# Kernel tuning notes

Measured on AMD Instinct MI355X. Metric: run time of the kernel, lower is better.

The kernel has to match this reference:

```python
"""Hybrid decoder layer with parallel head groups (Hymba-style integration).

One trunk layer (DEPTH = 1) followed by a final RMSNorm.
  token-mixer sub-layer : RMSNorm -> ONE combined input projection whose columns are
      partitioned between two head groups:
        group A (8 heads x 64): sliding-window GQA (window 128, 2 KV heads), learned
            per-head attention sinks, T5 relative-position bias (shared table), banded blocks
        group B (4 heads): multi-head latent attention (DeepSeek-V3 style): low-rank
            compressed q and kv with RMSNorm on the latents, decoupled rotary key shared
            by all heads; dense causal, swept in 128-query blocks
      per-group RMSNorm (learned gains) -> concatenation -> ONE output projection -> residual add
  channel-mixer sub-layer : RMSNorm -> up-projection (gate|value) -> causal depthwise conv
      (width 3) over positions -> SiLU(gate) * value -> down-projection -> residual add
Inputs : x (BATCH, SEQ, D_MODEL) float32, positions (BATCH, SEQ) int32 and parameters.
Output : (BATCH, SEQ, D_MODEL).
"""
import math
import jax, jax.numpy as jnp
from jax import lax
import numpy as np

D_MODEL = 1024
BATCH = 2
SEQ = 16384
DEPTH = 1

A_HEADS = 8
A_KV_HEADS = 2
A_HEAD_DIM = 64
WINDOW = 128
BLK = WINDOW
A_WIDTH = A_HEADS * A_HEAD_DIM
NUM_BUCKETS = 32
T5_MAX_DIST = 128
B_HEADS = 4
Q_LORA = 256
KV_LORA = 128
NOPE_DIM = 128
ROPE_DIM = 64
V_DIM = 128
ROPE_THETA = 10000.0
QB = 128
B_WIDTH = B_HEADS * V_DIM
MIX_WIDTH = A_WIDTH + B_WIDTH
IN_SPLITS = (A_HEADS * A_HEAD_DIM, A_KV_HEADS * A_HEAD_DIM, A_KV_HEADS * A_HEAD_DIM,
             Q_LORA, KV_LORA, ROPE_DIM)
IN_COLS = sum(IN_SPLITS)
D_FF = 2816
CONV_W = 3
EPS = 1e-6
NEG = -1e30


def rmsnorm(x, g):
    xf = x.astype(jnp.float32)
    y = xf * lax.rsqrt(jnp.mean(xf * xf, axis=-1, keepdims=True) + EPS)
    return (y * g.astype(jnp.float32)).astype(x.dtype)


def t5_bucket(dist):
    """Unidirectional T5 bucket of a non-negative distance q - k."""
    max_exact = NUM_BUCKETS // 2
    n = jnp.maximum(dist, 0)
    large = max_exact + (jnp.log(jnp.maximum(n, 1).astype(jnp.float32) / max_exact)
                         / math.log(T5_MAX_DIST / max_exact)
                         * (NUM_BUCKETS - max_exact)).astype(jnp.int32)
    large = jnp.minimum(large, NUM_BUCKETS - 1)
    return jnp.where(n < max_exact, n, large)


def rope(x, ang):
    """Half-split rotary embedding; x (..., ROPE_DIM), ang broadcastable to (..., ROPE_DIM//2)."""
    half = x.shape[-1] // 2
    x1, x2 = x[..., :half].astype(jnp.float32), x[..., half:].astype(jnp.float32)
    c, s = jnp.cos(ang), jnp.sin(ang)
    return jnp.concatenate([x1 * c - x2 * s, x1 * s + x2 * c], axis=-1).astype(x.dtype)


def sliding_window_attention(q, k, v, sinks, bias_table):
    """q (B,S,HQ,dh), k/v (B,S,HKV,dh); causal window WINDOW, per-head sinks, T5 bias."""
    b, s, hq, dh = q.shape
    hkv = k.shape[2]
    g = hq // hkv
    nb = s // BLK
    qb = q.reshape(b, nb, BLK, hkv, g, dh)
    kb = k.reshape(b, nb, BLK, hkv, dh)
    vb = v.reshape(b, nb, BLK, hkv, dh)
    pad = jnp.zeros_like(kb[:, :1])
    kk = jnp.concatenate([jnp.concatenate([pad, kb[:, :-1]], axis=1), kb], axis=2)
    vv = jnp.concatenate([jnp.concatenate([pad, vb[:, :-1]], axis=1), vb], axis=2)
    scores = jnp.einsum('bnqhgd,bnkhd->bnhgqk', qb, kk).astype(jnp.float32) * (dh ** -0.5)
    q_idx = BLK + jnp.arange(BLK)
    k_idx = jnp.arange(2 * BLK)
    dist = q_idx[:, None] - k_idx[None, :]
    in_window = (dist >= 0) & (dist < WINDOW)
    not_pad = (jnp.arange(nb)[:, None, None] > 0) | (k_idx >= BLK)[None, None, :]
    mask = in_window[None] & not_pad
    bias = bias_table[t5_bucket(dist)].astype(jnp.float32)
    bias = jnp.transpose(bias, (2, 0, 1)).reshape(hkv, g, BLK, 2 * BLK)
    scores = jnp.where(mask[None, :, None, None], scores + bias, NEG)
    sink = sinks.astype(jnp.float32).reshape(1, 1, hkv, g, 1, 1)
    m = jnp.maximum(jnp.max(scores, axis=-1, keepdims=True), sink)
    p = jnp.exp(scores - m)
    denom = jnp.sum(p, axis=-1, keepdims=True) + jnp.exp(sink - m)
    out = jnp.einsum('bnhgqk,bnkhd->bnqhgd', (p / denom).astype(v.dtype), vv)
    return out.reshape(b, s, hq * dh)


def dense_causal_attention(q, k, v):
    """q/k (B,S,H,dqk), v (B,S,H,dv); exact causal softmax attention, 128-query blocks."""
    b, s, h, dqk = q.shape
    dv = v.shape[-1]
    nb = s // QB
    scale = dqk ** -0.5
    k_pos = jnp.arange(s)

    def block(n):
        qs = lax.dynamic_slice_in_dim(q, n * QB, QB, axis=1)
        sc = jnp.einsum('bqhd,bkhd->bhqk', qs, k).astype(jnp.float32) * scale
        causal = (n * QB + jnp.arange(QB))[:, None] >= k_pos[None, :]
        p = jax.nn.softmax(jnp.where(causal, sc, NEG), axis=-1)
        return jnp.einsum('bhqk,bkhd->bqhd', p.astype(v.dtype), v)

    out = lax.map(block, jnp.arange(nb))
    return jnp.transpose(out, (1, 0, 2, 3, 4)).reshape(b, s, h * dv)


def causal_dwconv(u, w, bias):
    """u (B,S,C), w (CONV_W,C), bias (C): y[t] = sum_j w[j] * u[t - (CONV_W-1) + j] + bias."""
    s = u.shape[1]
    up = jnp.pad(u, ((0, 0), (CONV_W - 1, 0), (0, 0)))
    return sum(up[:, j:j + s] * w[j] for j in range(CONV_W)) + bias


def setup_inputs(seed: int = 0) -> dict:
    key = jax.random.key(seed)
    ks = jax.random.split(key, 20)
    f32 = jnp.float32

    def w(k, shape, fan_in):
        return jax.random.normal(k, shape, f32) * fan_in ** -0.5

    def gain(k, shape):
        return 1.0 + 0.05 * jax.random.normal(k, shape, f32)

    x = jax.random.normal(ks[0], (BATCH, SEQ, D_MODEL), f32)
    offsets = jax.random.randint(ks[1], (BATCH, 1), 0, 4096, dtype=jnp.int32)
    positions = offsets + jnp.arange(SEQ, dtype=jnp.int32)[None, :]
    return {
        "x": x,
        "positions": positions,
        "rel_bias_table": 0.5 * jax.random.normal(ks[2], (NUM_BUCKETS, A_HEADS), f32),
        "attn_norm_g": gain(ks[3], (DEPTH, D_MODEL)),
        "w_in": w(ks[4], (DEPTH, D_MODEL, IN_COLS), D_MODEL),
        "sinks": 0.5 * jax.random.normal(ks[5], (DEPTH, A_HEADS), f32),
        "q_norm_g": gain(ks[6], (DEPTH, Q_LORA)),
        "w_q_b": w(ks[7], (DEPTH, Q_LORA, B_HEADS * (NOPE_DIM + ROPE_DIM)), Q_LORA),
        "kv_norm_g": gain(ks[8], (DEPTH, KV_LORA)),
        "w_kv_b": w(ks[9], (DEPTH, KV_LORA, B_HEADS * (NOPE_DIM + V_DIM)), KV_LORA),
        "a_out_norm_g": gain(ks[10], (DEPTH, A_WIDTH)),
        "b_out_norm_g": gain(ks[11], (DEPTH, B_WIDTH)),
        "w_out": w(ks[12], (DEPTH, MIX_WIDTH, D_MODEL), MIX_WIDTH),
        "ffn_norm_g": gain(ks[13], (DEPTH, D_MODEL)),
        "w_up": w(ks[14], (DEPTH, D_MODEL, 2 * D_FF), D_MODEL),
        "conv_w": w(ks[15], (DEPTH, CONV_W, 2 * D_FF), CONV_W),
        "conv_b": 0.01 * jax.random.normal(ks[16], (DEPTH, 2 * D_FF), f32),
        "w_down": w(ks[17], (DEPTH, D_FF, D_MODEL), D_FF),
        "final_norm_g": gain(ks[18], (D_MODEL,)),
    }


def reference(x, positions, rel_bias_table, attn_norm_g, w_in, sinks, q_norm_g, w_q_b,
              kv_norm_g, w_kv_b, a_out_norm_g, b_out_norm_g, w_out, ffn_norm_g, w_up,
              conv_w, conv_b, w_down, final_norm_g):
    b, s, _ = x.shape
    inv_freq = ROPE_THETA ** (-jnp.arange(0, ROPE_DIM, 2, dtype=jnp.float32) / ROPE_DIM)
    ang = positions.astype(jnp.float32)[..., None] * inv_freq
    cuts = np.cumsum(IN_SPLITS)[:-1].tolist()

    for l in range(DEPTH):
        h = rmsnorm(x, attn_norm_g[l])
        proj = h @ w_in[l]
        qa, ka, va, c_q, c_kv, k_pe = jnp.split(proj, cuts, axis=-1)

        qa = qa.reshape(b, s, A_HEADS, A_HEAD_DIM)
        ka = ka.reshape(b, s, A_KV_HEADS, A_HEAD_DIM)
        va = va.reshape(b, s, A_KV_HEADS, A_HEAD_DIM)
        out_a = sliding_window_attention(qa, ka, va, sinks[l], rel_bias_table)

        qb = (rmsnorm(c_q, q_norm_g[l]) @ w_q_b[l]).reshape(b, s, B_HEADS, NOPE_DIM + ROPE_DIM)
        q_nope, q_pe = qb[..., :NOPE_DIM], qb[..., NOPE_DIM:]
        q_pe = rope(q_pe, ang[:, :, None, :])
        kv = (rmsnorm(c_kv, kv_norm_g[l]) @ w_kv_b[l]).reshape(b, s, B_HEADS, NOPE_DIM + V_DIM)
        k_nope, vb = kv[..., :NOPE_DIM], kv[..., NOPE_DIM:]
        k_pe = jnp.broadcast_to(rope(k_pe, ang)[:, :, None, :], (b, s, B_HEADS, ROPE_DIM))
        qm = jnp.concatenate([q_nope, q_pe], axis=-1)
        km = jnp.concatenate([k_nope, k_pe], axis=-1)
        out_b = dense_causal_attention(qm, km, vb)

        mixed = jnp.concatenate([rmsnorm(out_a, a_out_norm_g[l]),
                                 rmsnorm(out_b, b_out_norm_g[l])], axis=-1)
        x = x + mixed @ w_out[l]

        h = rmsnorm(x, ffn_norm_g[l])
        u = causal_dwconv(h @ w_up[l], conv_w[l], conv_b[l])
        gate, val = u[..., :D_FF], u[..., D_FF:]
        x = x + (jax.nn.silu(gate) * val) @ w_down[l]

    return rmsnorm(x, final_norm_g)
```

## Files before the change

### kernel.hip

```cpp
#include <hip/hip_runtime.h>
#include <hip/hip_cooperative_groups.h>
#include <cstdio>
#include <cstdint>
namespace cg = cooperative_groups;

namespace pg8 {
#define PG8_LAS __attribute__((address_space(3)))
typedef unsigned short bf16_t;
typedef short bf16x8 __attribute__((ext_vector_type(8)));
typedef float f32x4 __attribute__((ext_vector_type(4)));
typedef unsigned u32x4 __attribute__((ext_vector_type(4)));
constexpr int BM = 256, BK = 64, HALF = 128, HTB = HALF * BK * 2  , STAGE_BYTES = 8 * HTB, NXCD = 8, WGM = 8;

__host__ __device__ __forceinline__ int lds_byte(int r, int c) { const int st = (r >> 4) * 2 + (c >> 5), rr = r & 15, cc = c & 31, ob = rr * 64 + cc * 2; return st * 1024 + (ob ^ (((ob >> 9) & 1) << 5)); }
__host__ __device__ __forceinline__ void stage_rc(int b, int& R, int& C) { const int st = b / 1024, sb = b % 1024, swz = sb ^ (((sb >> 9) & 1) << 5); R = (st >> 1) * 16 + swz / 64; C = (st & 1) * 32 + (swz % 64) / 2; }
__host__ __device__ __forceinline__ int perm32(int rho) { const int n = rho >> 4, i = rho & 15; return 8 * (i >> 2) + 4 * n + (i & 3); }

struct Unit { int pm, pn; };
struct Gemm { const bf16_t* A; const bf16_t* Bt; int M, N, K; };

struct StaticOrder {
    int nM, nN, nwg, G, c;
    __host__ __device__ void init(int M, int N, int G_, int c_) { nM = M / BM; nN = N / BM; nwg = nM * nN; G = G_; c = c_; }
    __host__ __device__ bool next(int i, Unit& u) const {
        const long L = (long)i * G + c; if (L >= nwg) return false;
        int wgid = (int)L; { const int q = nwg / NXCD, r = nwg % NXCD, xcd = wgid % NXCD, off = wgid / NXCD; wgid = (xcd < r ? xcd * (q + 1) : r * (q + 1) + (xcd - r) * q) + off; }
        const int nig = WGM * nN, gid = wgid / nig, fm = gid * WGM, gsz = (nM - fm) < WGM ? (nM - fm) : WGM;
        u.pm = fm + ((wgid % nig) % gsz); u.pn = (wgid % nig) / gsz; return true;
    }
    __device__ __forceinline__ void a_ready(const Unit&) const {}
    __device__ __forceinline__ void done(const Unit&) const {}
};


typedef unsigned u32x2 __attribute__((ext_vector_type(2)));
__device__ __forceinline__ unsigned cvt_pk_bf16(float lo, float hi) { unsigned r; asm volatile("v_cvt_pk_bf16_f32 %0, %1, %2" : "=v"(r) : "v"(lo), "v"(hi)); return r; }
__device__ __forceinline__ u32x4 pack8(f32x4 a, f32x4 b) { u32x4 w; w.x = cvt_pk_bf16(a[0], a[1]); w.y = cvt_pk_bf16(a[2], a[3]); w.z = cvt_pk_bf16(b[0], b[1]); w.w = cvt_pk_bf16(b[2], b[3]); return w; }
__device__ __forceinline__ u32x2 pack4(f32x4 a) { u32x2 w; w.x = cvt_pk_bf16(a[0], a[1]); w.y = cvt_pk_bf16(a[2], a[3]); return w; }
__device__ __forceinline__ float dot4(f32x4 a) { return (a[0] * a[0] + a[1] * a[1]) + (a[2] * a[2] + a[3] * a[3]); }
__device__ __forceinline__ float red_fq(float s) { s += __shfl_xor(s, 16); s += __shfl_xor(s, 32); return s; }

constexpr float RMS_EPS = 1e-6f;
constexpr float LOG2E = 1.4426950408889634f;
constexpr float C_A = 0.125f * LOG2E;
constexpr float C_B = 0.07216878364870322f * LOG2E;

struct EpiInProj {
    static constexpr bool PERM = true, AFTER_DRAIN = false;
    bf16_t *QA, *KA, *VA, *CQ, *CKV, *KB; float *ssq_q, *ssq_kv; const float* cs;
    __device__ __forceinline__ void operator()(const f32x4 (&acc)[2][2][4][2], const Unit& u, int wr, int wc, int fr, int fq) const {
        const int row0 = u.pm * BM + wr * 64 + fr, cw = wc * 32 + 8 * fq, pn = u.pn;
#pragma unroll
        for (int ai = 0; ai < 2; ++ai)
#pragma unroll
            for (int m = 0; m < 4; ++m) {
                const unsigned row = (unsigned)(row0 + ai * HALF + m * 16);
                if (pn < 2) {
#pragma unroll
                    for (int bj = 0; bj < 2; ++bj) *(u32x4*)(QA + row * 512 + pn * 256 + bj * HALF + cw) = pack8(acc[ai][bj][m][0] * C_A, acc[ai][bj][m][1] * C_A);
                } else if (pn == 2) {
                    *(u32x4*)(KA + row * 128 + cw) = pack8(acc[ai][0][m][0], acc[ai][0][m][1]);
                    *(u32x4*)(VA + row * 128 + cw) = pack8(acc[ai][1][m][0], acc[ai][1][m][1]);
                } else if (pn == 3) {
                    float s = 0.f;
#pragma unroll
                    for (int bj = 0; bj < 2; ++bj) { const f32x4 v0 = acc[ai][bj][m][0], v1 = acc[ai][bj][m][1]; s += dot4(v0) + dot4(v1);
                        *(u32x4*)(CQ + row * 256 + bj * HALF + cw) = pack8(v0, v1); }
                    s = red_fq(s); if (fq == 0) atomicAdd(ssq_q + row, s);
                } else {
                    { const f32x4 v0 = acc[ai][0][m][0], v1 = acc[ai][0][m][1]; float s = dot4(v0) + dot4(v1);
                      *(u32x4*)(CKV + row * 128 + cw) = pack8(v0, v1); s = red_fq(s); if (fq == 0) atomicAdd(ssq_kv + row, s); }
                    if (wc < 2) {
                        const int d = 4 * (4 * wc + fq); const f32x4 x1 = acc[ai][1][m][0], x2 = acc[ai][1][m][1];
                        const f32x4 c = *(const f32x4*)(cs + row * 64 + d), sn = *(const f32x4*)(cs + row * 64 + 32 + d);
                        const u32x2 y1 = pack4(x1 * c - x2 * sn), y2 = pack4(x1 * sn + x2 * c);
#pragma unroll
                        for (int h = 0; h < 4; ++h) { *(u32x2*)(KB + row * 768 + 192 * h + 128 + d) = y1; *(u32x2*)(KB + row * 768 + 192 * h + 160 + d) = y2; }
                    }
                }
                asm volatile("" ::: "memory");
            }
    }
};
struct EpiQB {
    static constexpr bool PERM = true, AFTER_DRAIN = false;
    bf16_t* QB; const float* ssq_q; const float* cs;
    __device__ __forceinline__ void operator()(const f32x4 (&acc)[2][2][4][2], const Unit& u, int wr, int wc, int fr, int fq) const {
        const int row0 = u.pm * BM + wr * 64 + fr, cw = wc * 32 + 8 * fq, pn = u.pn;
#pragma unroll
        for (int ai = 0; ai < 2; ++ai)
#pragma unroll
            for (int m = 0; m < 4; ++m) {
                const unsigned row = (unsigned)(row0 + ai * HALF + m * 16);
                const float rs = __builtin_amdgcn_rsqf(ssq_q[row] * (1.0f / 256.0f) + RMS_EPS) * C_B;
                if (pn < 2) {
#pragma unroll
                    for (int bj = 0; bj < 2; ++bj) *(u32x4*)(QB + row * 768 + 192 * (2 * pn + bj) + cw) = pack8(acc[ai][bj][m][0] * rs, acc[ai][bj][m][1] * rs);
                } else {
                    const int d = 4 * (4 * (wc & 1) + fq);
                    const f32x4 c = *(const f32x4*)(cs + row * 64 + d), sn = *(const f32x4*)(cs + row * 64 + 32 + d);
#pragma unroll
                    for (int bj = 0; bj < 2; ++bj) { const int h = 2 * bj + (wc >> 1); const f32x4 x1 = acc[ai][bj][m][0] * rs, x2 = acc[ai][bj][m][1] * rs;
                        *(u32x2*)(QB + row * 768 + 192 * h + 128 + d) = pack4(x1 * c - x2 * sn); *(u32x2*)(QB + row * 768 + 192 * h + 160 + d) = pack4(x1 * sn + x2 * c); }
                }
                asm volatile("" ::: "memory");
            }
    }
};
struct EpiKVB {
    static constexpr bool PERM = true, AFTER_DRAIN = false;
    bf16_t *KB, *VB; const float* ssq_kv;
    __device__ __forceinline__ void operator()(const f32x4 (&acc)[2][2][4][2], const Unit& u, int wr, int wc, int fr, int fq) const {
        const int row0 = u.pm * BM + wr * 64 + fr, cw = wc * 32 + 8 * fq, h = u.pn;
#pragma unroll
        for (int ai = 0; ai < 2; ++ai)
#pragma unroll
            for (int m = 0; m < 4; ++m) {
                const unsigned row = (unsigned)(row0 + ai * HALF + m * 16);
                const float rs = __builtin_amdgcn_rsqf(ssq_kv[row] * (1.0f / 128.0f) + RMS_EPS);
                *(u32x4*)(KB + row * 768 + 192 * h + cw) = pack8(acc[ai][0][m][0] * rs, acc[ai][0][m][1] * rs);
                *(u32x4*)(VB + row * 512 + 128 * h + cw) = pack8(acc[ai][1][m][0] * rs, acc[ai][1][m][1] * rs);
                asm volatile("" ::: "memory");
            }
    }
};
struct EpiOut {
    static constexpr bool PERM = false, AFTER_DRAIN = false;
    const float* x; float* X1; bf16_t* HB; float* ssq;
    __device__ __forceinline__ void operator()(const f32x4 (&acc)[2][2][4][2], const Unit& u, int wr, int wc, int fr, int fq) const {
        const int row0 = u.pm * BM + wr * 64 + fr, col0 = u.pn * BM + wc * 32 + 4 * fq;
#pragma unroll
        for (int ai = 0; ai < 2; ++ai)
#pragma unroll
            for (int m = 0; m < 4; ++m) {
                const unsigned row = (unsigned)(row0 + ai * HALF + m * 16); const unsigned off = row * 1024u + (unsigned)col0; float s = 0.f;
#pragma unroll
                for (int bj = 0; bj < 2; ++bj)
#pragma unroll
                    for (int n = 0; n < 2; ++n) { const unsigned o = off + (unsigned)(bj * HALF + n * 16); const f32x4 v = *(const f32x4*)(x + o) + acc[ai][bj][m][n];
                        *(f32x4*)(X1 + o) = v; *(u32x2*)(HB + o) = pack4(v); s += dot4(v); }
                s = red_fq(s); if (fq == 0) atomicAdd(ssq + row, s);
                asm volatile("" ::: "memory");
            }
    }
};
struct EpiUp {
    static constexpr bool PERM = true, AFTER_DRAIN = false;
    bf16_t* U; const float* ssq;
    __device__ __forceinline__ void operator()(const f32x4 (&acc)[2][2][4][2], const Unit& u, int wr, int wc, int fr, int fq) const {
        const int row0 = u.pm * BM + wr * 64 + fr, cw = u.pn * BM + wc * 32 + 8 * fq;
#pragma unroll
        for (int ai = 0; ai < 2; ++ai)
#pragma unroll
            for (int m = 0; m < 4; ++m) {
                const unsigned row = (unsigned)(row0 + ai * HALF + m * 16);
                const float rs = __builtin_amdgcn_rsqf(ssq[row] * (1.0f / 1024.0f) + RMS_EPS);
#pragma unroll
                for (int bj = 0; bj < 2; ++bj) *(u32x4*)(U + row * 5632 + bj * HALF + cw) = pack8(acc[ai][bj][m][0] * rs, acc[ai][bj][m][1] * rs);
                asm volatile("" ::: "memory");
            }
    }
};
struct EpiDown {
    static constexpr bool PERM = false, AFTER_DRAIN = false;
    float* X; float* ssq;
    __device__ __forceinline__ void operator()(const f32x4 (&acc)[2][2][4][2], const Unit& u, int wr, int wc, int fr, int fq) const {
        const int row0 = u.pm * BM + wr * 64 + fr, col0 = u.pn * BM + wc * 32 + 4 * fq;
#pragma unroll
        for (int ai = 0; ai < 2; ++ai)
#pragma unroll
            for (int m = 0; m < 4; ++m) {
                const unsigned row = (unsigned)(row0 + ai * HALF + m * 16); const unsigned off = row * 1024u + (unsigned)col0; float s = 0.f;
#pragma unroll
                for (int bj = 0; bj < 2; ++bj)
#pragma unroll
                    for (int n = 0; n < 2; ++n) { const unsigned o = off + (unsigned)(bj * HALF + n * 16); const f32x4 v = *(const f32x4*)(X + o) + acc[ai][bj][m][n];
                        *(f32x4*)(X + o) = v; s += dot4(v); }
                s = red_fq(s); if (fq == 0) atomicAdd(ssq + row, s);
                asm volatile("" ::: "memory");
            }
    }
};

template <class Epi, class Sched, bool ALIGN_EPI = false, bool SP2 = false>
__device__ __forceinline__ void gemm_phase(PG8_LAS unsigned char* lds, const Gemm g, const Sched& S, const Epi& E, const int wid) {
    int lane_v; asm volatile("v_mbcnt_lo_u32_b32 %0, -1, 0\n\tv_mbcnt_hi_u32_b32 %0, -1, %0" : "=v"(lane_v));
    const int lane = lane_v, tid = wid * 64 + lane, wr = wid >> 2, wc = wid & 3, fr = lane & 15, fq = lane >> 4;
    int K_o = g.K; asm volatile("" : "+s"(K_o));
    const int K = K_o, nt = K / BK;
    unsigned voffA[2], voffB[2];
#pragma unroll
    for (int i = 0; i < 2; ++i) { int R, C; stage_rc(tid * 16 + i * 8192, R, C); const int Rb = Epi::PERM ? ((R & ~31) + perm32(R & 31)) : R;
        voffA[i] = (unsigned)(R * K + C) * 2u; voffB[i] = (unsigned)(Rb * K + C) * 2u; }
    const size_t kstep = (size_t)(BK * 2);
    const size_t hstep = (size_t)HALF * K * 2;
    const size_t tstep = 2 * hstep;
    const unsigned ldsw = (unsigned)wid * 1024u;
    const int aoff = lds_byte(wr * 64 + fr, fq * 8), boff = lds_byte(wc * 32 + fr, fq * 8);
#define PG8_SA(b, h) (((b) * 2 + (h)) * HTB)
#define PG8_SB(b, h) ((4 + (b) * 2 + (h)) * HTB)
#define PG8_STAGE(bufoff, gbase, voff) do { _Pragma("unroll") for (int _i = 0; _i < 2; ++_i) \
        __builtin_amdgcn_global_load_lds((const unsigned*)((const char*)(gbase) + (voff)[_i]), (PG8_LAS unsigned*)(lds + (bufoff) + ldsw + _i * 8192), 16, 0, 0); } while (0)
#define PG8_LDA(dst, b, h) do { _Pragma("unroll") for (int m = 0; m < 4; ++m) _Pragma("unroll") for (int k = 0; k < 2; ++k) dst[m][k] = *(const PG8_LAS bf16x8*)(lds + PG8_SA(b, h) + aoff + m * 2048 + k * 1024); } while (0)
#define PG8_LDB(dst, b, h) do { _Pragma("unroll") for (int n = 0; n < 2; ++n) _Pragma("unroll") for (int k = 0; k < 2; ++k) dst[n][k] = *(const PG8_LAS bf16x8*)(lds + PG8_SB(b, h) + boff + n * 2048 + k * 1024); } while (0)
#define PG8_MMA(ai, bj, At, Bt) do { __builtin_amdgcn_s_setprio(1); _Pragma("unroll") for (int m = 0; m < 4; ++m) _Pragma("unroll") for (int n = 0; n < 2; ++n) _Pragma("unroll") for (int k = 0; k < 2; ++k) \
        acc[ai][bj][m][n] = __builtin_amdgcn_mfma_f32_16x16x32_bf16(Bt[n][k], At[m][k], acc[ai][bj][m][n], 0, 0, 0); __builtin_amdgcn_s_setprio(0); } while (0)
#define PG8_WAIT_V(n) asm volatile("s_waitcnt vmcnt(" #n ")" ::: "memory")
#define PG8_WAIT_L(n) asm volatile("s_waitcnt lgkmcnt(" #n ")" ::: "memory")
#define PG8_BAR __builtin_amdgcn_s_barrier()
#define PG8_SCHED __builtin_amdgcn_sched_barrier(0)
    Unit cur, nxt; int ui = 0;
    if (!S.next(0, cur)) return;
    f32x4 acc[2][2][4][2];
#pragma unroll
    for (int a = 0; a < 2; ++a)
#pragma unroll
        for (int b = 0; b < 2; ++b)
#pragma unroll
            for (int m = 0; m < 4; ++m)
#pragma unroll
                for (int n = 0; n < 2; ++n) acc[a][b][m][n] = (f32x4){0.f, 0.f, 0.f, 0.f};
    bf16x8 At[4][2], B0[2][2], B1[2][2];
    const char* cA = (const char*)g.A + (size_t)cur.pm * tstep; const char* cB = (const char*)g.Bt + (size_t)cur.pn * tstep;
    S.a_ready(cur);
    if constexpr (SP2) {
        PG8_STAGE(PG8_SB(0, 0), cB, voffB); PG8_STAGE(PG8_SB(0, 1), cB + hstep, voffB); PG8_STAGE(PG8_SA(0, 0), cA, voffA); PG8_STAGE(PG8_SA(0, 1), cA + hstep, voffA);
        if (wr == 1) PG8_BAR;
        PG8_WAIT_V(2); PG8_BAR;
        PG8_STAGE(PG8_SB(1, 0), cB + kstep, voffB); PG8_STAGE(PG8_SA(1, 0), cA + kstep, voffA); PG8_STAGE(PG8_SB(1, 1), cB + hstep + kstep, voffB);
        PG8_WAIT_V(6); PG8_BAR;
    } else {
        PG8_STAGE(PG8_SB(0, 0), cB, voffB); PG8_STAGE(PG8_SA(0, 0), cA, voffA); PG8_STAGE(PG8_SB(0, 1), cB + hstep, voffB); PG8_STAGE(PG8_SA(0, 1), cA + hstep, voffA);
        if (wr == 1) PG8_BAR;
        PG8_WAIT_V(4); PG8_BAR;
        PG8_STAGE(PG8_SB(1, 0), cB + kstep, voffB); PG8_STAGE(PG8_SA(1, 0), cA + kstep, voffA); PG8_STAGE(PG8_SB(1, 1), cB + hstep + kstep, voffB);
        PG8_WAIT_V(6); PG8_BAR;
    }
    for (;;) {
        const bool has_next = S.next(ui + 1, nxt);
        const char* nA = has_next ? (const char*)g.A + (size_t)nxt.pm * tstep : cA; const char* nB = has_next ? (const char*)g.Bt + (size_t)nxt.pn * tstep : cB;
        for (int t = 0; t < nt; t += 2) {
            const bool last = (t == nt - 2);
            const char* a1 = cA + (size_t)(t + 1) * kstep;
            const char* a2 = last ? nA : cA + (size_t)(t + 2) * kstep; const char* b2 = last ? nB : cB + (size_t)(t + 2) * kstep;
            const char* a3 = a2 + kstep; const char* b3 = b2 + kstep;
            if (last && has_next) S.a_ready(nxt);
            if constexpr (SP2) {
            PG8_LDB(B0, 0, 0); PG8_LDB(B1, 0, 1); PG8_SCHED; PG8_LDA(At, 0, 0); PG8_STAGE(PG8_SA(1, 1), a1 + hstep, voffA);
            PG8_WAIT_V(8); PG8_WAIT_L(0); PG8_BAR; PG8_MMA(0, 0, At, B0); PG8_MMA(0, 1, At, B1); PG8_BAR; PG8_SCHED;
            PG8_LDA(At, 0, 1); PG8_STAGE(PG8_SB(0, 0), b2, voffB); PG8_STAGE(PG8_SB(0, 1), b2 + hstep, voffB); PG8_STAGE(PG8_SA(0, 0), a2, voffA);
            PG8_WAIT_V(8); PG8_WAIT_L(0); PG8_BAR; PG8_MMA(1, 0, At, B0); PG8_MMA(1, 1, At, B1); PG8_BAR; PG8_SCHED;
            PG8_LDB(B0, 1, 0); PG8_LDB(B1, 1, 1); PG8_SCHED; PG8_LDA(At, 1, 0); PG8_STAGE(PG8_SA(0, 1), a2 + hstep, voffA);
            PG8_WAIT_V(8); PG8_WAIT_L(0); PG8_BAR; PG8_MMA(0, 0, At, B0); PG8_MMA(0, 1, At, B1); PG8_BAR; PG8_SCHED;
            PG8_LDA(At, 1, 1); PG8_STAGE(PG8_SB(1, 0), b3, voffB); PG8_STAGE(PG8_SB(1, 1), b3 + hstep, voffB); PG8_STAGE(PG8_SA(1, 0), a3, voffA);
            PG8_WAIT_V(8); PG8_WAIT_L(0); PG8_BAR; PG8_MMA(1, 0, At, B0); PG8_MMA(1, 1, At, B1); PG8_BAR; PG8_SCHED;
            } else {
            PG8_LDB(B0, 0, 0); PG8_SCHED; PG8_LDA(At, 0, 0); PG8_STAGE(PG8_SA(1, 1), a1 + hstep, voffA);
            PG8_WAIT_L(8); PG8_BAR; PG8_WAIT_L(0); PG8_MMA(0, 0, At, B0); PG8_BAR; PG8_SCHED;
            PG8_LDB(B1, 0, 1); PG8_STAGE(PG8_SB(0, 0), b2, voffB);
            PG8_BAR; PG8_WAIT_L(0); PG8_MMA(0, 1, At, B1); PG8_BAR;
            PG8_LDA(At, 0, 1); PG8_STAGE(PG8_SA(0, 0), a2, voffA);
            PG8_BAR; PG8_WAIT_L(0); PG8_MMA(1, 0, At, B0); PG8_BAR; PG8_SCHED;
            PG8_STAGE(PG8_SB(0, 1), b2 + hstep, voffB);
            PG8_WAIT_V(6); PG8_BAR; PG8_MMA(1, 1, At, B1); PG8_BAR;
            PG8_LDB(B0, 1, 0); PG8_SCHED; PG8_LDA(At, 1, 0); PG8_STAGE(PG8_SA(0, 1), a2 + hstep, voffA);
            PG8_WAIT_L(8); PG8_BAR; PG8_WAIT_L(0); PG8_MMA(0, 0, At, B0); PG8_BAR; PG8_SCHED;
            PG8_LDB(B1, 1, 1); PG8_STAGE(PG8_SB(1, 0), b3, voffB);
            PG8_BAR; PG8_WAIT_L(0); PG8_MMA(0, 1, At, B1); PG8_BAR;
            PG8_LDA(At, 1, 1); PG8_STAGE(PG8_SA(1, 0), a3, voffA);
            PG8_BAR; PG8_WAIT_L(0); PG8_MMA(1, 0, At, B0); PG8_BAR; PG8_SCHED;
            PG8_STAGE(PG8_SB(1, 1), b3 + hstep, voffB);
            PG8_WAIT_V(6); PG8_BAR; PG8_MMA(1, 1, At, B1); PG8_BAR;
            }
        }
        if constexpr (ALIGN_EPI) { if (wr == 0) PG8_BAR; }
        if constexpr (!Epi::AFTER_DRAIN) { E(acc, cur, wr, wc, fr, fq); S.done(cur); }
        if (!has_next) break;
#pragma unroll
        for (int a = 0; a < 2; ++a)
#pragma unroll
            for (int b = 0; b < 2; ++b)
#pragma unroll
                for (int m = 0; m < 4; ++m)
#pragma unroll
                    for (int n = 0; n < 2; ++n) acc[a][b][m][n] = (f32x4){0.f, 0.f, 0.f, 0.f};
        cur = nxt; cA = nA; cB = nB; ++ui;
        if constexpr (ALIGN_EPI) { if (wr == 1) PG8_BAR; }
    }
    PG8_WAIT_V(0);
    if constexpr (!ALIGN_EPI) { if (wr == 0) PG8_BAR; }
    PG8_BAR;
    if constexpr (Epi::AFTER_DRAIN) { E.fused(acc, cur, wr, wc, fr, fq, lds, wid, lane); S.done(cur); }
#undef PG8_SA
#undef PG8_SB
#undef PG8_STAGE
#undef PG8_LDA
#undef PG8_LDB
#undef PG8_MMA
#undef PG8_WAIT_V
#undef PG8_WAIT_L
#undef PG8_BAR
#undef PG8_SCHED
}
}

namespace att {
typedef unsigned short bf16_t;
typedef short bf16x8 __attribute__((ext_vector_type(8)));
typedef short s16x4 __attribute__((ext_vector_type(4)));
typedef float f32x16 __attribute__((ext_vector_type(16)));
typedef float f32x4 __attribute__((ext_vector_type(4)));
typedef unsigned u32x4 __attribute__((ext_vector_type(4)));
constexpr int NW = 8, QBLK = 32, KVBLK = 64, QB = NW * QBLK;
constexpr float THRL = 8.f;
#define SBAR() __builtin_amdgcn_sched_barrier(0)
__device__ __forceinline__ int crow(int r, int hi) { return (r & 3) + 8 * (r >> 2) + 4 * hi; }
__device__ __forceinline__ unsigned cvtpk(float lo, float hi) { unsigned r; asm volatile("v_cvt_pk_bf16_f32 %0, %1, %2" : "=v"(r) : "v"(lo), "v"(hi)); return r; }
__device__ __forceinline__ int v_rd_base(int lane) { return ((lane & 3) << 3) | (((lane >> 2) & 3) << 6) | (((lane >> 4) & 1) << 5) | (((lane >> 5) & 1) << 8); }
__device__ __forceinline__ void mask_tile(f32x16& p0, f32x16& p1, int dq, unsigned W) {
    const float NEG = -__builtin_inff();
#pragma unroll
    for (int r = 0; r < 16; ++r) { const int c = (r & 3) + 8 * (r >> 2);
        if ((unsigned)(dq - c) >= W) p0[r] = NEG;
        if ((unsigned)(dq - c - 32) >= W) p1[r] = NEG; }
}
__device__ __forceinline__ void bias_tile(f32x16& p0, f32x16& p1, int dq, const float* tb) {
#pragma unroll
    for (int r = 0; r < 16; ++r) { const int c = (r & 3) + 8 * (r >> 2);
        p0[r] += tb[(dq - c) & 255];
        p1[r] += tb[(dq - c - 32) & 255]; }
}
__device__ __forceinline__ void partialSM(f32x16& p0, f32x16& p1, float& m_reg, float& mn, float& alpha) {
    float pmax = p0[0];
#pragma unroll
    for (int r = 1; r < 16; ++r) pmax = fmaxf(pmax, p0[r]);
#pragma unroll
    for (int r = 0; r < 16; ++r) pmax = fmaxf(pmax, p1[r]);
    { auto rr = __builtin_amdgcn_permlane32_swap(__float_as_uint(pmax), __float_as_uint(pmax), false, false);
      pmax = fmaxf(__uint_as_float(rr[0]), __uint_as_float(rr[1])); }
    if (__builtin_expect(__all((pmax - m_reg) <= THRL), 1)) { mn = m_reg; alpha = 1.f; }
    else { mn = fmaxf(m_reg, pmax); alpha = __builtin_amdgcn_exp2f(m_reg - mn); m_reg = mn; }
#pragma unroll
    for (int r = 0; r < 16; ++r) p0[r] -= mn;
#pragma unroll
    for (int r = 0; r < 16; ++r) p1[r] -= mn;
#pragma unroll
    for (int r = 0; r < 16; ++r) p0[r] = __builtin_amdgcn_exp2f(p0[r]);
}
__device__ __forceinline__ void finishSM(f32x16& p0, f32x16& p1, float alpha, float& l_reg, bf16x8& pa0, bf16x8& pa1, bf16x8& pa2, bf16x8& pa3) {
#pragma unroll
    for (int r = 0; r < 16; ++r) p1[r] = __builtin_amdgcn_exp2f(p1[r]);
    float ps = 0;
#pragma unroll
    for (int r = 0; r < 16; ++r) ps += p0[r];
#pragma unroll
    for (int r = 0; r < 16; ++r) ps += p1[r];
    { auto rr = __builtin_amdgcn_permlane32_swap(__float_as_uint(ps), __float_as_uint(ps), false, false);
      ps = __uint_as_float(rr[0]) + __uint_as_float(rr[1]); }
    l_reg = l_reg * alpha + ps;
#define PK4(P, B_, OUT) do { unsigned a0 = cvtpk(P[B_+0], P[B_+1]), a1 = cvtpk(P[B_+2], P[B_+3]);                          \
        unsigned b0 = cvtpk(P[B_+4], P[B_+5]), b1 = cvtpk(P[B_+6], P[B_+7]);                                             \
        auto r0 = __builtin_amdgcn_permlane32_swap(a0, b0, false, false); auto r1 = __builtin_amdgcn_permlane32_swap(a1, b1, false, false); \
        u32x4 w = {r0[0], r1[0], r0[1], r1[1]}; OUT = *reinterpret_cast<bf16x8*>(&w); } while (0)
    PK4(p0, 0, pa0); PK4(p0, 8, pa1); PK4(p1, 0, pa2); PK4(p1, 8, pa3);
#undef PK4
}

template <int DQK, int DV, int LDQ, int LDK, int LDV, int LDO, bool SWA, int NQR>
struct Body {
    static constexpr int KROW = DQK * 2, SHM_K = KVBLK * KROW, SHM_V = KVBLK * DV * 2, NCB = DV / 32, KS_STR = 2 * NCB * 512, HF_STR = NCB * 512;
    static constexpr int ND = DQK / 16, NKP = (DQK == 192) ? 3 : 1, NVP = DV / 64, NDV = DV / 32;
    static constexpr int OFF_V = 0, OFF_K = 2 * SHM_V, OFF_WS = OFF_K + 2 * SHM_K, OFF_TBL = OFF_WS + NW * 64 * 4, OFF_QL = OFF_TBL + 2048, NQL_LDS = DQK / 16 - NQR, QL_WAVE = QBLK * NQL_LDS * 32, LDS_BYTES = OFF_QL + NW * QL_WAVE;
    static constexpr bool SK = SWA;
    static_assert((DQK == 192 || DQK == 64) && (DV == 128 || DV == 64), "geometry");
    struct Ref { const bf16_t* Q; const bf16_t* K; const bf16_t* V; bf16_t* O; int P0; const float* bias; float sink; };
    struct Seam { bf16x8 qr[NQR]; bf16x8 st_k[NKP]; bf16x8 st_v[NVP]; };

    static __device__ __forceinline__ int kswz(int row, int colB) { return row * KROW + (colB ^ ((row & 7) << 4)); }
    static __device__ __forceinline__ int v_st(int k, int c) { const int kk = (k & ~0xC) | ((k & 4) << 1) | ((k & 8) >> 1); return ((kk >> 3) * NCB + (c >> 5)) * 512 + ((kk & 7) * 32 + (c & 31)) * 2; }
    static __device__ __forceinline__ void kpiece(int tid, int p, int& row, int& col) {
        if (DQK == 192) { if (p < 2) { row = (tid >> 4) + 32 * p; col = (tid & 15) * 8; } else { row = tid >> 3; col = 128 + (tid & 7) * 8; } }
        else { row = tid >> 3; col = (tid & 7) * 8; }
    }
    static __device__ __forceinline__ void vpiece(int tid, int p, int& row, int& col) {
        if (DV == 128) { row = (tid >> 4) + 32 * p; col = (tid & 15) * 8; } else { row = tid >> 3; col = (tid & 7) * 8; }
    }
    static __device__ __forceinline__ int swa_jlo(int P0, int W) { const int lowk = P0 - W + 1; return lowk > 0 ? lowk / KVBLK : 0; }

    template <int KB>
    static __device__ __forceinline__ void qkt(f32x16& p0, f32x16& p1, const char* K_lds, int r32, int hi, const bf16x8* qr, const char* qlw, bool act) {
        if (SK && !act) { const float NEG = -__builtin_inff();
#pragma unroll
            for (int r = 0; r < 16; ++r) { p0[r] = NEG; p1[r] = NEG; } return; }
        p0 = f32x16{}; p1 = f32x16{};
        const char* kb[4];
#pragma unroll
        for (int dd = 0; dd < 4; ++dd) kb[dd] = K_lds + KB * SHM_K + kswz(r32, (dd * 16 + hi * 8) * 2);
#pragma unroll
        for (int d0 = 0; d0 < ND; ++d0) { const char* a = kb[d0 & 3] + (d0 >> 2) * 128;
            if (ND > 8 && (d0 & 3) == 0 && d0 > 0) SBAR();
            bf16x8 b0 = *reinterpret_cast<const bf16x8*>(a);
            bf16x8 b1 = *reinterpret_cast<const bf16x8*>(a + 32 * KROW);
            bf16x8 qf;
            if (d0 < NQR) qf = qr[d0 < NQR ? d0 : 0]; else qf = *reinterpret_cast<const bf16x8*>(qlw + (((2 * (d0 - NQR) + hi) * 16) ^ ((r32 & 7) << 4)));
            p0 = __builtin_amdgcn_mfma_f32_32x32x16_bf16(b0, qf, p0, 0, 0, 0);
            p1 = __builtin_amdgcn_mfma_f32_32x32x16_bf16(b1, qf, p1, 0, 0, 0); }
    }
    template <int VB>
    static __device__ __forceinline__ void pv_tile(f32x16* o, int vb0, bf16x8 pa0, bf16x8 pa1, bf16x8 pa2, bf16x8 pa3, bool act) {
        if (SK && !act) return;
#define TRRD(dst, off) asm volatile("ds_read_b64_tr_b16 %0, %1 offset:%2" : "=&v"(dst) : "v"(vb0), "i"(off) : "memory")
#define PV_D0(d0) do { s16x4 l0, l1, l2, l3, h0, h1, h2, h3; constexpr int b_ = VB * SHM_V + (d0) * 512; \
        TRRD(l0, b_); TRRD(h0, b_ + HF_STR); TRRD(l1, b_ + KS_STR); TRRD(h1, b_ + KS_STR + HF_STR); TRRD(l2, b_ + 2 * KS_STR); TRRD(h2, b_ + 2 * KS_STR + HF_STR); TRRD(l3, b_ + 3 * KS_STR); TRRD(h3, b_ + 3 * KS_STR + HF_STR); \
        asm volatile("s_waitcnt lgkmcnt(0)" ::: "memory"); SBAR(); \
        o[d0] = __builtin_amdgcn_mfma_f32_32x32x16_bf16(pa0, (bf16x8){l0[0], l0[1], l0[2], l0[3], h0[0], h0[1], h0[2], h0[3]}, o[d0], 0, 0, 0);   \
        o[d0] = __builtin_amdgcn_mfma_f32_32x32x16_bf16(pa1, (bf16x8){l1[0], l1[1], l1[2], l1[3], h1[0], h1[1], h1[2], h1[3]}, o[d0], 0, 0, 0);   \
        o[d0] = __builtin_amdgcn_mfma_f32_32x32x16_bf16(pa2, (bf16x8){l2[0], l2[1], l2[2], l2[3], h2[0], h2[1], h2[2], h2[3]}, o[d0], 0, 0, 0);   \
        o[d0] = __builtin_amdgcn_mfma_f32_32x32x16_bf16(pa3, (bf16x8){l3[0], l3[1], l3[2], l3[3], h3[0], h3[1], h3[2], h3[3]}, o[d0], 0, 0, 0); } while (0)
        PV_D0(0); PV_D0(1); if constexpr (NDV == 4) { PV_D0(2); PV_D0(3); }
#undef PV_D0
#undef TRRD
    }

#define VMW() asm volatile("s_waitcnt vmcnt(0)" ::: "memory")
#define VMWN(n) asm volatile("s_waitcnt vmcnt(%0)" :: "i"(n) : "memory")
#define SLOAD_H(Kp, Vp, k0) do { \
        _Pragma("unroll") for (int p_ = 0; p_ < NVP; ++p_) { int rr_, cc_; vpiece(tid, p_, rr_, cc_); S.st_v[p_] = *reinterpret_cast<const bf16x8*>((Vp) + (unsigned)(((k0) + rr_) * LDV + cc_)); } \
        _Pragma("unroll") for (int p_ = 0; p_ < NKP; ++p_) { int rr_, cc_; kpiece(tid, p_, rr_, cc_); S.st_k[p_] = *reinterpret_cast<const bf16x8*>((Kp) + (unsigned)(((k0) + rr_) * LDK + cc_)); } } while (0)
#define SWRITE_HK(bf) do { _Pragma("unroll") for (int p_ = 0; p_ < NKP; ++p_) { int rr_, cc_; kpiece(tid, p_, rr_, cc_); *(bf16x8*)(K_lds + (bf) * SHM_K + kswz(rr_, cc_ * 2)) = S.st_k[p_]; } } while (0)
#define SWRITE_HV(bf) do { _Pragma("unroll") for (int p_ = 0; p_ < NVP; ++p_) { int rr_, cc_; vpiece(tid, p_, rr_, cc_); *(bf16x8*)(V_lds + (bf) * SHM_V + v_st(rr_, cc_)) = S.st_v[p_]; } } while (0)
#define SWRITE_H(bf) do { SWRITE_HV(bf); SWRITE_HK(bf); } while (0)
#define QLOAD(ref) do { _Pragma("unroll") for (int d0 = 0; d0 < NQR; ++d0) S.qr[d0] = *reinterpret_cast<const bf16x8*>((ref).Q + (size_t)(wid * QBLK + r32) * LDQ + d0 * 16 + hi * 8); } while (0)
#define QLDS_FILL(ref) do { if constexpr (NQL_LDS > 0) { bf16x8 t_[NQL_LDS]; \
        _Pragma("unroll") for (int e_ = 0; e_ < NQL_LDS; ++e_) t_[e_] = *reinterpret_cast<const bf16x8*>((ref).Q + (size_t)(wid * QBLK + r32) * LDQ + (NQR + e_) * 16 + hi * 8); \
        _Pragma("unroll") for (int e_ = 0; e_ < NQL_LDS; ++e_) *(bf16x8*)(lds + OFF_QL + wid * QL_WAVE + r32 * (NQL_LDS * 32) + (((2 * e_ + hi) * 16) ^ ((r32 & 7) << 4))) = t_[e_]; \
        asm volatile("s_waitcnt lgkmcnt(0)" ::: "memory"); } } while (0)

    static __device__ __forceinline__ void block(const Ref& cur, int skv, int W, char* lds, const int wid) {
        int lane_v; asm volatile("v_mbcnt_lo_u32_b32 %0, -1, 0\n\tv_mbcnt_hi_u32_b32 %0, -1, %0" : "=v"(lane_v));
        const int lane = lane_v, tid = wid * 64 + lane, r32 = lane & 31, hi = lane >> 5;
        Seam S;
        const int j_lo = swa_jlo(cur.P0, W);
        int j_hi = (cur.P0 + QB - 1) / KVBLK + 1; if (j_hi > skv / KVBLK) j_hi = skv / KVBLK;
        const int NT = j_hi - j_lo;
        const int qlo = cur.P0 + wid * QBLK, qm = qlo + r32 - 4 * hi;
        char* V_lds = lds + OFF_V; char* K_lds = lds + OFF_K;
        float* ws = (float*)(lds + OFF_WS) + wid * 64; float* li_l = ws, * al_l = ws + 32;
        const float* tb = (const float*)(lds + OFF_TBL);
        const char* qlw = lds + OFF_QL + wid * QL_WAVE + r32 * (NQL_LDS * 32);
        float m_reg = SWA ? cur.sink : -1e30f, l_reg = SWA ? 1.f : 0.f; f32x16 o[NDV];
#pragma unroll
        for (int d_ = 0; d_ < NDV; ++d_) o[d_] = f32x16{};
        const int vb0 = (int)(uintptr_t)V_lds + v_rd_base(lane);
        const bf16_t* Kh = cur.K; const bf16_t* Vh = cur.V;
#define KBASE(t) ((j_lo + (t)) * KVBLK)
#define ACT(t) (KBASE(t) <= qlo + QBLK - 1 && KBASE(t) + KVBLK - 1 >= qlo - W + 1)
        QLOAD(cur); QLDS_FILL(cur);
        if (SWA) { if (tid < 256) ((float*)(lds + OFF_TBL))[tid] = tid < 128 ? cur.bias[tid] : 0.f; }
        SLOAD_H(Kh, Vh, KBASE(0)); VMW(); SWRITE_H(0);
        __syncthreads();
        for (int t = 0; t < NT; ++t) {
            const int bo = t & 1;
            f32x16 p0, p1; float mn, alpha; bf16x8 pa0, pa1, pa2, pa3;
            const bool act = ACT(t);
            if (t + 1 < NT) { SLOAD_H(Kh, Vh, KBASE(t + 1)); }
            SBAR();
            if (bo == 0) qkt<0>(p0, p1, K_lds, r32, hi, S.qr, qlw, act); else qkt<1>(p0, p1, K_lds, r32, hi, S.qr, qlw, act);
            { const int kb_ = KBASE(t);
              if (!SK || act) { if (SWA) bias_tile(p0, p1, qm - kb_, tb);
                  if (kb_ + KVBLK - 1 > qlo || kb_ <= qlo + QBLK - 1 - W) mask_tile(p0, p1, qm - kb_, (unsigned)W); } }
            partialSM(p0, p1, m_reg, mn, alpha);
            if (__any(alpha < 1.f)) { if (hi == 0) al_l[r32] = alpha; asm volatile("s_waitcnt lgkmcnt(0)" ::: "memory");
#pragma unroll
                for (int d_ = 0; d_ < NDV; ++d_)
#pragma unroll
                    for (int r = 0; r < 16; ++r) o[d_][r] *= al_l[crow(r, hi)]; }
            finishSM(p0, p1, alpha, l_reg, pa0, pa1, pa2, pa3); SBAR();
            if (bo == 0) pv_tile<0>(o, vb0, pa0, pa1, pa2, pa3, act); else pv_tile<1>(o, vb0, pa0, pa1, pa2, pa3, act);
            SBAR();
            if (t + 1 < NT) { VMW(); if (bo == 0) { SWRITE_H(1); } else { SWRITE_H(0); } }
            __syncthreads();
        }
        if (hi == 0) li_l[r32] = l_reg; asm volatile("s_waitcnt lgkmcnt(0)" ::: "memory");
        float rli[16];
#pragma unroll
        for (int r = 0; r < 16; ++r) rli[r] = __builtin_amdgcn_rcpf(li_l[crow(r, hi)]);
        bf16_t* Ow = cur.O + (size_t)(wid * QBLK) * LDO;
#pragma unroll
        for (int r = 0; r < 16; ++r) { const int orow = crow(r, hi);
#pragma unroll
            for (int d0 = 0; d0 < NDV; ++d0) { const float v = o[d0][r] * rli[r];
                const float vn = __shfl_xor(v, 1);
                if ((r32 & 1) == 0) *(unsigned*)(Ow + (size_t)orow * LDO + d0 * 32 + r32) = cvtpk(v, vn); } }
        __syncthreads();
#undef KBASE
#undef ACT
    }
#undef VMW
#undef VMWN
#undef SLOAD_H
#undef SWRITE_HK
#undef SWRITE_HV
#undef SWRITE_H
#undef QLOAD
#undef QLDS_FILL
};
#undef SBAR
}

constexpr int NWAVES = 8;
constexpr int BATCH = 2, SEQ = 16384, DM = 1024, MTOK = BATCH * SEQ;
constexpr int IN_COLS = 1216, IN_N = 1280, QB_N = 768, KVB_N = 1024, QL = 256, KVL = 128, DFF = 2816, UP_N = 5632;
constexpr float LOG2E_F = 1.4426950408889634f;
#ifndef MLA_NQR
#define MLA_NQR 8
#endif

constexpr size_t MiB = 1u << 20;
constexpr size_t WS_CTL = 0, CTL_ZERO_BYTES = 1 * MiB;
constexpr size_t WS_BIAS = 1 * MiB;
constexpr size_t WS_WIN = 2 * MiB, WS_WQB = 5 * MiB, WS_WKVB = 6 * MiB, WS_WOUT = 7 * MiB, WS_WUP = 9 * MiB, WS_WDOWN = 20 * MiB;
constexpr size_t WS_CS = 26 * MiB;
constexpr size_t WS_H0 = 34 * MiB;
constexpr size_t WS_QA = 98 * MiB, WS_KA = 130 * MiB, WS_VA = 138 * MiB, WS_CQ = 146 * MiB, WS_CKV = 162 * MiB, WS_QB = 170 * MiB, WS_KB = 218 * MiB, WS_VB = 266 * MiB, WS_MIX = 298 * MiB;
constexpr size_t WS_ACT = 98 * MiB;
constexpr size_t WS_U = 274 * MiB;
constexpr size_t WS_END = 450 * MiB;

constexpr int RING_BYTES = 131072, LDS_BYTES = 147456;

#define GAS __attribute__((address_space(1)))
#define LAS __attribute__((address_space(3)))
typedef unsigned short bf16;
typedef unsigned v4u __attribute__((ext_vector_type(4)));
typedef unsigned v2u __attribute__((ext_vector_type(2)));
typedef float f32x4 __attribute__((ext_vector_type(4)));
#define LDS_WAIT() asm volatile("s_waitcnt lgkmcnt(0)" ::: "memory")
__device__ __forceinline__ unsigned f2bf(float f) { unsigned u = __builtin_bit_cast(unsigned, f); return (u + 0x7fffu + ((u >> 16) & 1u)) >> 16; }
__device__ __forceinline__ unsigned pk2(float lo, float hi) { return f2bf(lo) | (f2bf(hi) << 16); }
__device__ __forceinline__ float bf2f(unsigned short b) { return __builtin_bit_cast(float, (unsigned)b << 16); }
__device__ __forceinline__ float wave_sum(float v) {
#pragma unroll
    for (int o = 1; o < 64; o <<= 1) v += __shfl_xor(v, o);
    return v;
}

typedef GAS unsigned gu32;
#define RLX_AGENT __ATOMIC_RELAXED, __HIP_MEMORY_SCOPE_AGENT
constexpr size_t WS_BAR = 768 * 1024;
constexpr int MISC_OFF = 147456 - 64;
#define XB_TMO      128
#define XB_XCNT(j)  (256  + 64 * (j))
#define XB_XSUB(j)  (1280 + 64 * (j))
#define XB_XGEN(j)  (2304 + 64 * (j))
#define XB_TOP      3328
#define XB_TOPGEN   3392
#define XCD_BAR_WORDS 3456
#define XB_SPIN_CAP (1u << 18)

__device__ __forceinline__ unsigned xb_ld(unsigned* p)              { return __hip_atomic_load(p, __ATOMIC_RELAXED, __HIP_MEMORY_SCOPE_AGENT); }
__device__ __forceinline__ unsigned xb_add(unsigned* p, unsigned v) { return __hip_atomic_fetch_add(p, v, __ATOMIC_RELAXED, __HIP_MEMORY_SCOPE_AGENT); }
__device__ __forceinline__ unsigned xb_xcc_id() { return (unsigned)__builtin_amdgcn_s_getreg((3 << 11) | 20) & 0xFu; }
#define XB_SPIN(cond, bar) do { unsigned _sp = 0; while (cond) { __builtin_amdgcn_s_sleep(1); \
    if ((++_sp & 255u) == 0u) { if (xb_ld(&(bar)[XB_TMO])) break; if (_sp > XB_SPIN_CAP) { atomicAdd(&(bar)[XB_TMO], 1u); break; } } } } while (0)

struct XcdBarrier {
    unsigned* bar; unsigned x;
    volatile LAS unsigned* st;
};

__device__ __forceinline__ XcdBarrier xcd_barrier_post(unsigned* bar, volatile LAS unsigned* st, bool leader) {
    XcdBarrier b; b.bar = bar; b.x = xb_xcc_id(); b.st = st;
    if (leader) (void)xb_add(&bar[XB_XCNT(b.x)], 1u);
    return b;
}
__device__ __forceinline__ void xcd_barrier_complete(unsigned* bar, unsigned x, unsigned& nloc, unsigned& nx) {
    const unsigned G = gridDim.x * gridDim.y * gridDim.z;
    unsigned sum, cnt, mine, sp = 0u;
    for (;;) {
        sum = 0u; cnt = 0u; mine = 0u;
#pragma unroll
        for (unsigned j = 0; j < 16; ++j) { const unsigned c = xb_ld(&bar[XB_XCNT(j)]); sum += c; cnt += (c > 0u) ? 1u : 0u; mine = (j == x) ? c : mine; }
        if (sum == G) break;
        __builtin_amdgcn_s_sleep(1);
        if ((++sp & 255u) == 0u) { if (xb_ld(&bar[XB_TMO])) break; if (sp > XB_SPIN_CAP) { atomicAdd(&bar[XB_TMO], 1u); break; } }
    }
    nloc = mine > 0u ? mine : 1u; nx = cnt > 0u ? cnt : 1u;
}

__device__ __forceinline__ void xcd_barrier(const XcdBarrier& b, bool leader) {
    asm volatile("s_waitcnt vmcnt(0)" ::: "memory");
    __syncthreads();
    if (leader) {
        unsigned* bar = b.bar;
        __builtin_amdgcn_s_waitcnt(0);
        unsigned nloc = b.st[0], nx = b.st[1];
        if (nloc == 0u) { xcd_barrier_complete(bar, b.x, nloc, nx); b.st[0] = nloc; b.st[1] = nx; }
        const unsigned old = xb_add(&bar[XB_XSUB(b.x)], 1u);
        const unsigned gen = old / nloc;
        if (old + 1u == (gen + 1u) * nloc) {
            __builtin_amdgcn_fence(__ATOMIC_RELEASE, "agent");
            asm volatile("s_waitcnt vmcnt(0)" ::: "memory");
            const unsigned og = xb_add(&bar[XB_TOP], 1u);
            const unsigned tg = og / nx;
            if (og + 1u == (tg + 1u) * nx) xb_add(&bar[XB_TOPGEN], 1u);
            else XB_SPIN(xb_ld(&bar[XB_TOPGEN]) == tg, bar);
            __builtin_amdgcn_fence(__ATOMIC_ACQUIRE, "agent");
            xb_add(&bar[XB_XGEN(b.x)], 1u);
            asm volatile("s_waitcnt vmcnt(0)" ::: "memory");
        } else {
            XB_SPIN(xb_ld(&bar[XB_XGEN(b.x)]) == gen, bar);
            __builtin_amdgcn_fence(__ATOMIC_ACQUIRE, "agent");
            asm volatile("s_waitcnt vmcnt(0)" ::: "memory");
        }
    }
    __syncthreads();
}

struct Args { const float* in[19]; const int* pos; float* out; unsigned char* ws; };

__device__ __forceinline__ int dst_row(int mode, int n) {
    if (mode == 1) {
        if (n < 1152) return n; const int e = n - 1152, d = e & 31, hf = e >> 5; return 1152 + 8 * (d >> 2) + 4 * hf + (d & 3);
    } else if (mode == 2) {
        const int h = n / 192, e = n - h * 192; if (e < 128) return 128 * h + e; const int ee = e - 128, d = ee & 31, hf = ee >> 5; return 512 + 64 * h + 8 * (d >> 2) + 4 * hf + (d & 3);
    } else if (mode == 3) {
        if (n < DFF) return 256 * (n >> 7) + (n & 127); const int v = n - DFF; return 256 * (v >> 7) + 128 + (v & 127);
    }
    return n;
}
__device__ __forceinline__ void p0_transpose_item(const float* W, int K, int N, const float* gk, bf16* WT, int mode, LAS float* scr, int item, int lane) {
    const int nblk = N / 32, kb = item / nblk, nb = item % nblk, k0 = 64 * kb, n0 = 32 * nb;
#pragma unroll 8
    for (int i = 0; i < 32; ++i) { const int kk = 2 * i + (lane >> 5); float w = W[(size_t)(k0 + kk) * N + n0 + (lane & 31)]; if (gk) w *= gk[k0 + kk]; scr[kk * 33 + (lane & 31)] = w; }
    LDS_WAIT(); asm volatile("" ::: "memory");
    const int c = lane & 7;
#pragma unroll
    for (int j = 0; j < 4; ++j) { const int n = (lane >> 3) + 8 * j; const LAS float* s = scr + (8 * c) * 33 + n;
        v4u o; o.x = pk2(s[0 * 33], s[1 * 33]); o.y = pk2(s[2 * 33], s[3 * 33]); o.z = pk2(s[4 * 33], s[5 * 33]); o.w = pk2(s[6 * 33], s[7 * 33]);
        *(GAS v4u*)(WT + (size_t)dst_row(mode, n0 + n) * K + k0 + 8 * c) = o; }
    LDS_WAIT(); asm volatile("" ::: "memory");
}
__device__ __forceinline__ void rms_row_to_bf16(const float* xrow, const float* g, bf16* orow, int lane) {
    const GAS f32x4* xr = (const GAS f32x4*)xrow + lane; const GAS f32x4* gr = (const GAS f32x4*)g + lane;
    f32x4 v[4]; float s = 0.f;
#pragma unroll
    for (int j = 0; j < 4; ++j) { v[j] = xr[64 * j]; s += (v[j].x * v[j].x + v[j].y * v[j].y) + (v[j].z * v[j].z + v[j].w * v[j].w); }
    const float rstd = 1.f / sqrtf(wave_sum(s) * (1.f / DM) + 1e-6f);
    GAS unsigned long long* o8 = (GAS unsigned long long*)orow + lane;
#pragma unroll
    for (int j = 0; j < 4; ++j) { const f32x4 gg = gr[64 * j];
        o8[64 * j] = (unsigned long long)pk2(v[j].x * rstd * gg.x, v[j].y * rstd * gg.y) | ((unsigned long long)pk2(v[j].z * rstd * gg.z, v[j].w * rstd * gg.w) << 32); }
}
__device__ __forceinline__ int t5_bucket(int n) {
    if (n < 16) return n;
    int l = 16 + (int)(logf((float)n / 16.0f) / 2.0794415416798357f * 16.0f); return l < 31 ? l : 31;
}

typedef const __attribute__((address_space(4))) Args* KArgs;
__device__ __forceinline__ KArgs kargs_now() { KArgs p = (KArgs)__builtin_amdgcn_kernarg_segment_ptr(); asm volatile("" : "+s"(p)); return p; }
#define PTRS() KArgs A_ = kargs_now(); unsigned char* ws = A_->ws; (void)ws
#define SSQ_Q ((float*)(ws + WS_CTL))
#define SSQ_KV (SSQ_Q + MTOK)
#define SSQ2 (SSQ_Q + 2 * MTOK)
#define SSQ3 (SSQ_Q + 3 * MTOK)
#define P_BIAS2 ((float*)(ws + WS_BIAS))
#define P_W_IN_T ((bf16*)(ws + WS_WIN))
#define P_W_QB_T ((bf16*)(ws + WS_WQB))
#define P_W_KVB_T ((bf16*)(ws + WS_WKVB))
#define P_W_OUT_T ((bf16*)(ws + WS_WOUT))
#define P_W_UP_T ((bf16*)(ws + WS_WUP))
#define P_W_DOWN_T ((bf16*)(ws + WS_WDOWN))
#define P_CS ((float*)(ws + WS_CS))
#define P_H0 ((bf16*)(ws + WS_H0))
#define P_QA ((bf16*)(ws + WS_QA))
#define P_KA ((bf16*)(ws + WS_KA))
#define P_VA ((bf16*)(ws + WS_VA))
#define P_CQ ((bf16*)(ws + WS_CQ))
#define P_CKV ((bf16*)(ws + WS_CKV))
#define P_QB ((bf16*)(ws + WS_QB))
#define P_KB ((bf16*)(ws + WS_KB))
#define P_VB ((bf16*)(ws + WS_VB))
#define P_MIX ((bf16*)(ws + WS_MIX))
#define P_ACT ((bf16*)(ws + WS_ACT))
#define P_U ((bf16*)(ws + WS_U))

__global__ void __launch_bounds__(NWAVES * 64, 2) hymba_fwd(Args args) {
    extern __shared__ __attribute__((aligned(16))) unsigned char lds[];
    const int wave = __builtin_amdgcn_readfirstlane(threadIdx.x >> 6);
#define LANE_NOW(var) int var; asm volatile("v_mbcnt_lo_u32_b32 %0, -1, 0\n\tv_mbcnt_hi_u32_b32 %0, -1, %0" : "=v"(var))
    { LANE_NOW(l0_); if (wave == 0 && l0_ < 16) ((volatile LAS unsigned*)((LAS unsigned char*)lds + MISC_OFF))[l0_] = 0u; }
    __syncthreads();
#define GEO() int G = gridDim.x; asm volatile("" : "+s"(G)); int bx = blockIdx.x; asm volatile("" : "+s"(bx)); \
    const int vcu = (G % 8 == 0) ? (bx % 8) * (G / 8) + bx / 8 : bx, gw = vcu * NWAVES + wave, NGW = G * NWAVES, NGT = NGW * 64; (void)gw; (void)NGW; (void)NGT; (void)vcu
#define MK_XBAR(xb_) XcdBarrier xb_; { KArgs Ab_ = kargs_now(); xb_.bar = (unsigned*)(Ab_->ws + WS_BAR); xb_.x = xb_xcc_id(); xb_.st = (volatile LAS unsigned*)((LAS unsigned char*)lds + MISC_OFF); }
    { MK_XBAR(xb0_); LANE_NOW(l0_); if (wave == 0 && l0_ == 0) (void)xb_add(&xb0_.bar[XB_XCNT(xb0_.x)], 1u); }
#define GRID_BAR() do { MK_XBAR(xbb_); LANE_NOW(lb_); xcd_barrier(xbb_, wave == 0 && lb_ == 0); } while (0)

#ifndef NO_P0
    {   GEO();
    {
        PTRS(); const float* x = A_->in[0]; const float* rel_bias = A_->in[2]; const float* attn_g = A_->in[3]; const float* w_in = A_->in[4];
        const float* q_norm_g = A_->in[6]; const float* w_q_b = A_->in[7]; const float* kv_norm_g = A_->in[8]; const float* w_kv_b = A_->in[9]; const float* w_out = A_->in[12];
        const float* ffn_g = A_->in[13]; const float* w_up = A_->in[14]; const float* w_down = A_->in[17]; const int* pos = A_->pos;
        bf16* W_IN_T = P_W_IN_T; bf16* W_QB_T = P_W_QB_T; bf16* W_KVB_T = P_W_KVB_T; bf16* W_OUT_T = P_W_OUT_T; bf16* W_UP_T = P_W_UP_T; bf16* W_DOWN_T = P_W_DOWN_T; bf16* H0 = P_H0; float* CS = P_CS; float* bias2 = P_BIAS2;
        LANE_NOW(lane); const int gt = gw * 64 + lane;
        LAS float* scr = (LAS float*)((LAS unsigned char*)lds + wave * 16384);
        constexpr int I_IN = (DM / 64) * (IN_COLS / 32), I_QB = (QL / 64) * (QB_N / 32), I_KVB = (KVL / 64) * (KVB_N / 32), I_OUT = (DM / 64) * (DM / 32),
                      I_UP = (DM / 64) * (UP_N / 32), I_DOWN = (DFF / 64) * (DM / 32);
        constexpr int NITEMS = I_IN + I_QB + I_KVB + I_OUT + I_UP + I_DOWN;
        for (int it = gw; it < NITEMS; it += NGW) {
            int r = it;
            if (r < I_IN) { p0_transpose_item(w_in, DM, IN_COLS, nullptr, W_IN_T, 1, scr, r, lane); continue; } r -= I_IN;
            if (r < I_QB) { p0_transpose_item(w_q_b, QL, QB_N, q_norm_g, W_QB_T, 2, scr, r, lane); continue; } r -= I_QB;
            if (r < I_KVB) { p0_transpose_item(w_kv_b, KVL, KVB_N, kv_norm_g, W_KVB_T, 0, scr, r, lane); continue; } r -= I_KVB;
            if (r < I_OUT) { p0_transpose_item(w_out, DM, DM, nullptr, W_OUT_T, 0, scr, r, lane); continue; } r -= I_OUT;
            if (r < I_UP) { p0_transpose_item(w_up, DM, UP_N, ffn_g, W_UP_T, 3, scr, r, lane); continue; } r -= I_UP;
            p0_transpose_item(w_down, DFF, DM, nullptr, W_DOWN_T, 0, scr, r, lane);
        }
        for (int i = gt; i < (IN_N - IN_COLS) * DM / 8; i += NGT) ((GAS v4u*)(W_IN_T + (size_t)IN_COLS * DM))[i] = (v4u){0u, 0u, 0u, 0u};
        for (int m = gw; m < MTOK; m += NGW) rms_row_to_bf16(x + (size_t)m * DM, attn_g, H0 + (size_t)m * DM, lane);
        for (int i = gt; i < MTOK * 32; i += NGT) { const int t = i >> 5, d = i & 31;
            const float inv_freq = exp2f(-(float)d * (13.287712379549449f / 32.0f));
            const float ang = (float)pos[t] * inv_freq;
            double rev = (double)ang * 0.15915494309189535; rev -= rint(rev);
            const float fr = (float)rev;
            CS[(size_t)t * 64 + d] = __builtin_amdgcn_cosf(fr); CS[(size_t)t * 64 + 32 + d] = __builtin_amdgcn_sinf(fr); }
        for (int i = gt; i < 8 * 128; i += NGT) { const int h = i >> 7, dist = i & 127; bias2[i] = rel_bias[t5_bucket(dist) * 8 + h] * LOG2E_F; }
    }
    GRID_BAR();

    }
#endif
#ifndef NO_P1
    {   GEO();
    {
        PTRS();
        pg8::Gemm g{P_H0, P_W_IN_T, MTOK, IN_N, DM}; pg8::StaticOrder S; S.init(MTOK, IN_N, G, bx);
        pg8::EpiInProj E{P_QA, P_KA, P_VA, P_CQ, P_CKV, P_KB, SSQ_Q, SSQ_KV, P_CS};
        pg8::gemm_phase<pg8::EpiInProj, pg8::StaticOrder, true, true>((LAS unsigned char*)lds, g, S, E, wave);
    }
    GRID_BAR();

    }
#endif
#ifndef NO_P2
    {   GEO();
#ifndef NO_QB
    {
        PTRS();
        pg8::Gemm g{P_CQ, P_W_QB_T, MTOK, QB_N, QL}; pg8::StaticOrder S; S.init(MTOK, QB_N, G, bx);
        pg8::EpiQB E{P_QB, SSQ_Q, P_CS};
        pg8::gemm_phase<pg8::EpiQB, pg8::StaticOrder, true, true>((LAS unsigned char*)lds, g, S, E, wave);
    }
#endif
#ifndef NO_KVB
    {
        PTRS();
        pg8::Gemm g{P_CKV, P_W_KVB_T, MTOK, KVB_N, KVL}; pg8::StaticOrder S; S.init(MTOK, KVB_N, G, bx);
        pg8::EpiKVB E{P_KB, P_VB, SSQ_KV};
        pg8::gemm_phase<pg8::EpiKVB, pg8::StaticOrder, true, true>((LAS unsigned char*)lds, g, S, E, wave);
    }
#endif
    GRID_BAR();

    }
#endif
#ifndef NO_P3
    {   GEO();
#ifndef NO_MLA
    {
        PTRS(); bf16* QBb = P_QB; bf16* KBb = P_KB; bf16* VBb = P_VB; bf16* MIX = P_MIX;
        using BB = att::Body<192, 128, 768, 768, 512, 1024, false, MLA_NQR>;
        static_assert(BB::LDS_BYTES <= RING_BYTES, "attention LDS");
        constexpr int NQB = SEQ / 256, NIT = BATCH * 4 * (NQB / 2);
        for (int L = vcu; L < NIT; L += G)
            for (int pass = 0; pass < 2; ++pass) {
                const int bh = L / (NQB / 2), xq = L % (NQB / 2), b = bh >> 2, h = bh & 3, qb = pass ? NQB - 1 - xq : xq;
                BB::Ref r; const size_t row0 = (size_t)b * SEQ;
                r.Q = QBb + (row0 + (size_t)qb * 256) * 768 + 192 * h; r.K = KBb + row0 * 768 + 192 * h; r.V = VBb + row0 * 512 + 128 * h;
                r.O = MIX + (row0 + (size_t)qb * 256) * 1024 + 512 + 128 * h; r.P0 = qb * 256; r.bias = nullptr; r.sink = 0.f;
                BB::block(r, SEQ, SEQ, (char*)lds, wave);
            }
    }
#endif
#ifndef NO_SWA
    {
        PTRS(); bf16* QA = P_QA; bf16* KA = P_KA; bf16* VA = P_VA; bf16* MIX = P_MIX; const float* bias2 = P_BIAS2; const float* sinks = A_->in[5];
        using BA = att::Body<64, 64, 512, 128, 128, 1024, true, 4>;
        constexpr int NQB = SEQ / 256, NIT = BATCH * 8 * NQB;
        for (int L = vcu; L < NIT; L += G) {
            const int bh = L / NQB, qb = L % NQB, b = bh >> 3, h = bh & 7;
            BA::Ref r; const size_t row0 = (size_t)b * SEQ;
            r.Q = QA + (row0 + (size_t)qb * 256) * 512 + 64 * h; r.K = KA + row0 * 128 + 64 * (h >> 2); r.V = VA + row0 * 128 + 64 * (h >> 2);
            r.O = MIX + (row0 + (size_t)qb * 256) * 1024 + 64 * h; r.P0 = qb * 256; r.bias = bias2 + 128 * h; r.sink = sinks[h] * LOG2E_F;
            BA::block(r, SEQ, 128, (char*)lds, wave);
        }
    }
#endif
    GRID_BAR();

    }
#endif
#ifndef NO_P4
    {   GEO();
    { PTRS(); bf16* MIX = P_MIX; const float* a_out_g = A_->in[10]; const float* b_out_g = A_->in[11]; LANE_NOW(lane);
    for (int m = gw; m < MTOK; m += NGW) {
        GAS v4u* p = (GAS v4u*)(MIX + (size_t)m * 1024) + 2 * lane;
        const v4u a = p[0], b = p[1]; float f[16];
        const unsigned wv[8] = {a.x, a.y, a.z, a.w, b.x, b.y, b.z, b.w};
#pragma unroll
        for (int j = 0; j < 8; ++j) { f[2 * j] = __builtin_bit_cast(float, wv[j] << 16); f[2 * j + 1] = __builtin_bit_cast(float, wv[j] & 0xffff0000u); }
        float s = 0.f;
#pragma unroll
        for (int j = 0; j < 16; ++j) s += f[j] * f[j];
#pragma unroll
        for (int o = 1; o < 32; o <<= 1) s += __shfl_xor(s, o);
        const float rs = 1.f / sqrtf(s * (1.f / 512.f) + 1e-6f);
        const float* gp = (lane < 32 ? a_out_g : b_out_g) + 16 * (lane & 31);
        unsigned ow[8];
#pragma unroll
        for (int j = 0; j < 8; ++j) ow[j] = pk2(f[2 * j] * rs * gp[2 * j], f[2 * j + 1] * rs * gp[2 * j + 1]);
        p[0] = (v4u){ow[0], ow[1], ow[2], ow[3]}; p[1] = (v4u){ow[4], ow[5], ow[6], ow[7]};
    } }
    GRID_BAR();

    }
#endif
#ifndef NO_P5
    {   GEO();
    {
        PTRS();
        pg8::Gemm g{P_MIX, P_W_OUT_T, MTOK, DM, DM}; pg8::StaticOrder S; S.init(MTOK, DM, G, bx);
        pg8::EpiOut E{A_->in[0], A_->out, P_H0, SSQ2};
        pg8::gemm_phase<pg8::EpiOut, pg8::StaticOrder, true, true>((LAS unsigned char*)lds, g, S, E, wave);
    }
    GRID_BAR();

    }
#endif
#ifndef NO_P6
    {   GEO();
    { constexpr int b = 0;
        {
            PTRS();
            pg8::Gemm g{P_H0 + (size_t)b * SEQ * DM, P_W_UP_T, SEQ, UP_N, DM}; pg8::StaticOrder S; S.init(SEQ, UP_N, G, bx);
            pg8::EpiUp E{P_U, SSQ2 + (size_t)b * SEQ};
            pg8::gemm_phase<pg8::EpiUp, pg8::StaticOrder, true, true>((LAS unsigned char*)lds, g, S, E, wave);
        }
        GRID_BAR();
#ifndef NO_CONV
        {
            constexpr int NCG = DFF / 8, RCH = 64, NRC = SEQ / RCH;
            PTRS(); const bf16* U = P_U; bf16* ACT = P_ACT; const float* conv_w = A_->in[15]; const float* conv_b = A_->in[16];
            LANE_NOW(lane); const int gt = gw * 64 + lane;
            for (int task = gt; task < NCG * NRC; task += NGT) {
                const int cgi = task % NCG, rc = task / NCG, j0 = cgi * 8, t0 = rc * RCH;
                const int ug = 256 * (j0 >> 7) + (j0 & 127);
                float wg[3][8], wv[3][8], bg[8], bv[8];
                { const GAS f32x4* cwp = (const GAS f32x4*)conv_w + (j0 >> 2); const GAS f32x4* cbp = (const GAS f32x4*)conv_b + (j0 >> 2);
#pragma unroll
                for (int k = 0; k < 3; ++k) { const f32x4 a0 = cwp[k * (UP_N / 4)], a1 = cwp[k * (UP_N / 4) + 1], c0 = cwp[k * (UP_N / 4) + DFF / 4], c1 = cwp[k * (UP_N / 4) + DFF / 4 + 1];
#pragma unroll
                    for (int e = 0; e < 4; ++e) { wg[k][e] = a0[e]; wg[k][4 + e] = a1[e]; wv[k][e] = c0[e]; wv[k][4 + e] = c1[e]; } }
                const f32x4 a0 = cbp[0], a1 = cbp[1], c0 = cbp[DFF / 4], c1 = cbp[DFF / 4 + 1];
#pragma unroll
                for (int e = 0; e < 4; ++e) { bg[e] = a0[e]; bg[4 + e] = a1[e]; bv[e] = c0[e]; bv[4 + e] = c1[e]; } }
                float g2[8], g1[8], v2[8], v1[8];
#pragma unroll
                for (int e = 0; e < 8; ++e) { g2[e] = 0.f; g1[e] = 0.f; v2[e] = 0.f; v1[e] = 0.f; }
                if (t0 > 0) {
                    const v4u a2 = *(const GAS v4u*)(U + (size_t)(t0 - 2) * UP_N + ug), a1 = *(const GAS v4u*)(U + (size_t)(t0 - 1) * UP_N + ug);
                    const v4u c2 = *(const GAS v4u*)(U + (size_t)(t0 - 2) * UP_N + ug + 128), c1 = *(const GAS v4u*)(U + (size_t)(t0 - 1) * UP_N + ug + 128);
                    const unsigned A2[4] = {a2.x, a2.y, a2.z, a2.w}, A1[4] = {a1.x, a1.y, a1.z, a1.w}, C2[4] = {c2.x, c2.y, c2.z, c2.w}, C1[4] = {c1.x, c1.y, c1.z, c1.w};
#pragma unroll
                    for (int e = 0; e < 4; ++e) { g2[2 * e] = __builtin_bit_cast(float, A2[e] << 16); g2[2 * e + 1] = __builtin_bit_cast(float, A2[e] & 0xffff0000u);
                        g1[2 * e] = __builtin_bit_cast(float, A1[e] << 16); g1[2 * e + 1] = __builtin_bit_cast(float, A1[e] & 0xffff0000u);
                        v2[2 * e] = __builtin_bit_cast(float, C2[e] << 16); v2[2 * e + 1] = __builtin_bit_cast(float, C2[e] & 0xffff0000u);
                        v1[2 * e] = __builtin_bit_cast(float, C1[e] << 16); v1[2 * e + 1] = __builtin_bit_cast(float, C1[e] & 0xffff0000u); }
                }
                for (int t = t0; t < t0 + RCH; ++t) {
                    const v4u a0 = *(const GAS v4u*)(U + (size_t)t * UP_N + ug), c0 = *(const GAS v4u*)(U + (size_t)t * UP_N + ug + 128);
                    const unsigned A0[4] = {a0.x, a0.y, a0.z, a0.w}, C0[4] = {c0.x, c0.y, c0.z, c0.w};
                    float g0[8], v0[8], r[8];
#pragma unroll
                    for (int e = 0; e < 4; ++e) { g0[2 * e] = __builtin_bit_cast(float, A0[e] << 16); g0[2 * e + 1] = __builtin_bit_cast(float, A0[e] & 0xffff0000u);
                        v0[2 * e] = __builtin_bit_cast(float, C0[e] << 16); v0[2 * e + 1] = __builtin_bit_cast(float, C0[e] & 0xffff0000u); }
#pragma unroll
                    for (int e = 0; e < 8; ++e) {
                        const float gg = wg[0][e] * g2[e] + wg[1][e] * g1[e] + wg[2][e] * g0[e] + bg[e];
                        const float vv = wv[0][e] * v2[e] + wv[1][e] * v1[e] + wv[2][e] * v0[e] + bv[e];
                        r[e] = gg * __builtin_amdgcn_rcpf(1.f + __builtin_amdgcn_exp2f(-gg * LOG2E_F)) * vv;
                        g2[e] = g1[e]; g1[e] = g0[e]; v2[e] = v1[e]; v1[e] = v0[e];
                    }
                    *(GAS v4u*)(ACT + ((size_t)b * SEQ + t) * DFF + j0) = (v4u){pk2(r[0], r[1]), pk2(r[2], r[3]), pk2(r[4], r[5]), pk2(r[6], r[7])};
                }
            }
        }
#endif
        GRID_BAR();
    }
    { constexpr int b = 1;
        {
            PTRS();
            pg8::Gemm g{P_H0 + (size_t)b * SEQ * DM, P_W_UP_T, SEQ, UP_N, DM}; pg8::StaticOrder S; S.init(SEQ, UP_N, G, bx);
            pg8::EpiUp E{P_U, SSQ2 + (size_t)b * SEQ};
            pg8::gemm_phase<pg8::EpiUp, pg8::StaticOrder, true, true>((LAS unsigned char*)lds, g, S, E, wave);
        }
        GRID_BAR();
#ifndef NO_CONV
        {
            constexpr int NCG = DFF / 8, RCH = 64, NRC = SEQ / RCH;
            PTRS(); const bf16* U = P_U; bf16* ACT = P_ACT; const float* conv_w = A_->in[15]; const float* conv_b = A_->in[16];
            LANE_NOW(lane); const int gt = gw * 64 + lane;
            for (int task = gt; task < NCG * NRC; task += NGT) {
                const int cgi = task % NCG, rc = task / NCG, j0 = cgi * 8, t0 = rc * RCH;
                const int ug = 256 * (j0 >> 7) + (j0 & 127);
                float wg[3][8], wv[3][8], bg[8], bv[8];
                { const GAS f32x4* cwp = (const GAS f32x4*)conv_w + (j0 >> 2); const GAS f32x4* cbp = (const GAS f32x4*)conv_b + (j0 >> 2);
#pragma unroll
                for (int k = 0; k < 3; ++k) { const f32x4 a0 = cwp[k * (UP_N / 4)], a1 = cwp[k * (UP_N / 4) + 1], c0 = cwp[k * (UP_N / 4) + DFF / 4], c1 = cwp[k * (UP_N / 4) + DFF / 4 + 1];
#pragma unroll
                    for (int e = 0; e < 4; ++e) { wg[k][e] = a0[e]; wg[k][4 + e] = a1[e]; wv[k][e] = c0[e]; wv[k][4 + e] = c1[e]; } }
                const f32x4 a0 = cbp[0], a1 = cbp[1], c0 = cbp[DFF / 4], c1 = cbp[DFF / 4 + 1];
#pragma unroll
                for (int e = 0; e < 4; ++e) { bg[e] = a0[e]; bg[4 + e] = a1[e]; bv[e] = c0[e]; bv[4 + e] = c1[e]; } }
                float g2[8], g1[8], v2[8], v1[8];
#pragma unroll
                for (int e = 0; e < 8; ++e) { g2[e] = 0.f; g1[e] = 0.f; v2[e] = 0.f; v1[e] = 0.f; }
                if (t0 > 0) {
                    const v4u a2 = *(const GAS v4u*)(U + (size_t)(t0 - 2) * UP_N + ug), a1 = *(const GAS v4u*)(U + (size_t)(t0 - 1) * UP_N + ug);
                    const v4u c2 = *(const GAS v4u*)(U + (size_t)(t0 - 2) * UP_N + ug + 128), c1 = *(const GAS v4u*)(U + (size_t)(t0 - 1) * UP_N + ug + 128);
                    const unsigned A2[4] = {a2.x, a2.y, a2.z, a2.w}, A1[4] = {a1.x, a1.y, a1.z, a1.w}, C2[4] = {c2.x, c2.y, c2.z, c2.w}, C1[4] = {c1.x, c1.y, c1.z, c1.w};
#pragma unroll
                    for (int e = 0; e < 4; ++e) { g2[2 * e] = __builtin_bit_cast(float, A2[e] << 16); g2[2 * e + 1] = __builtin_bit_cast(float, A2[e] & 0xffff0000u);
                        g1[2 * e] = __builtin_bit_cast(float, A1[e] << 16); g1[2 * e + 1] = __builtin_bit_cast(float, A1[e] & 0xffff0000u);
                        v2[2 * e] = __builtin_bit_cast(float, C2[e] << 16); v2[2 * e + 1] = __builtin_bit_cast(float, C2[e] & 0xffff0000u);
                        v1[2 * e] = __builtin_bit_cast(float, C1[e] << 16); v1[2 * e + 1] = __builtin_bit_cast(float, C1[e] & 0xffff0000u); }
                }
                for (int t = t0; t < t0 + RCH; ++t) {
                    const v4u a0 = *(const GAS v4u*)(U + (size_t)t * UP_N + ug), c0 = *(const GAS v4u*)(U + (size_t)t * UP_N + ug + 128);
                    const unsigned A0[4] = {a0.x, a0.y, a0.z, a0.w}, C0[4] = {c0.x, c0.y, c0.z, c0.w};
                    float g0[8], v0[8], r[8];
#pragma unroll
                    for (int e = 0; e < 4; ++e) { g0[2 * e] = __builtin_bit_cast(float, A0[e] << 16); g0[2 * e + 1] = __builtin_bit_cast(float, A0[e] & 0xffff0000u);
                        v0[2 * e] = __builtin_bit_cast(float, C0[e] << 16); v0[2 * e + 1] = __builtin_bit_cast(float, C0[e] & 0xffff0000u); }
#pragma unroll
                    for (int e = 0; e < 8; ++e) {
                        const float gg = wg[0][e] * g2[e] + wg[1][e] * g1[e] + wg[2][e] * g0[e] + bg[e];
                        const float vv = wv[0][e] * v2[e] + wv[1][e] * v1[e] + wv[2][e] * v0[e] + bv[e];
                        r[e] = gg * __builtin_amdgcn_rcpf(1.f + __builtin_amdgcn_exp2f(-gg * LOG2E_F)) * vv;
                        g2[e] = g1[e]; g1[e] = g0[e]; v2[e] = v1[e]; v1[e] = v0[e];
                    }
                    *(GAS v4u*)(ACT + ((size_t)b * SEQ + t) * DFF + j0) = (v4u){pk2(r[0], r[1]), pk2(r[2], r[3]), pk2(r[4], r[5]), pk2(r[6], r[7])};
                }
            }
        }
#endif
        GRID_BAR();
    }

    }
#endif
#ifndef NO_P7
    {   GEO();
    {
        PTRS();
        pg8::Gemm g{P_ACT, P_W_DOWN_T, MTOK, DM, DFF}; pg8::StaticOrder S; S.init(MTOK, DM, G, bx);
        pg8::EpiDown E{A_->out, SSQ3};
        pg8::gemm_phase<pg8::EpiDown, pg8::StaticOrder, true, true>((LAS unsigned char*)lds, g, S, E, wave);
    }
    GRID_BAR();

    }
#endif
#ifndef NO_P8
    {   GEO();
    { PTRS(); float* out = A_->out; const float* final_g = A_->in[18]; const float* ssq3 = SSQ3; LANE_NOW(lane);
    for (int m = gw; m < MTOK; m += NGW) {
        GAS f32x4* xr = (GAS f32x4*)(out + (size_t)m * DM) + lane; const GAS f32x4* gr = (const GAS f32x4*)final_g + lane;
        const float rs = 1.f / sqrtf(ssq3[m] * (1.f / DM) + 1e-6f);
#pragma unroll
        for (int j = 0; j < 4; ++j) { const f32x4 v = xr[64 * j], gg = gr[64 * j]; xr[64 * j] = v * rs * gg; }
    } }
    }
#endif
}

extern "C" void kernel_launch(void* const* d_in, const int* in_sizes, int n_in, void* d_out, int out_size, void* d_ws, size_t ws_size, hipStream_t stream) {
    static int grid = 0;
    if (grid == 0) {
        if (n_in != 19 || in_sizes[0] != MTOK * DM || out_size != MTOK * DM || ws_size < WS_END) {
            fprintf(stderr, "kernel_launch: unexpected shapes (n_in %d, in0 %d, out %d, ws %zu)\n", n_in, n_in > 0 ? in_sizes[0] : -1, out_size, ws_size); grid = -1; return; }
        int dev = 0, cus = 0, per_cu = 0;
        (void)hipGetDevice(&dev); (void)hipDeviceGetAttribute(&cus, hipDeviceAttributeMultiprocessorCount, dev);
        if (hipFuncSetAttribute((const void*)hymba_fwd, hipFuncAttributeMaxDynamicSharedMemorySize, LDS_BYTES) != hipSuccess) { fprintf(stderr, "kernel_launch: hipFuncSetAttribute failed\n"); grid = -1; return; }
        if (hipOccupancyMaxActiveBlocksPerMultiprocessor(&per_cu, (const void*)hymba_fwd, NWAVES * 64, LDS_BYTES) != hipSuccess || per_cu < 1) { fprintf(stderr, "kernel_launch: occupancy query says %d\n", per_cu); per_cu = 1; }
        (void)hipGetLastError();
        grid = cus * 1;
        if (grid <= 0) grid = 256;
    }
    if (grid < 0) return;
    (void)hipMemsetAsync((char*)d_ws + WS_CTL, 0, CTL_ZERO_BYTES, stream);
    Args a{};
    for (int i = 0; i < 19; ++i) a.in[i] = (const float*)d_in[i];
    a.pos = (const int*)d_in[1]; a.out = (float*)d_out; a.ws = (unsigned char*)d_ws;
    void* kargs[] = {&a};
    hipError_t e = hipLaunchCooperativeKernel((const void*)hymba_fwd, dim3(grid), dim3(NWAVES * 64), kargs, LDS_BYTES, stream);
    if (e != hipSuccess) fprintf(stderr, "kernel_launch: cooperative launch failed: %s (grid %d)\n", hipGetErrorString(e), grid);
}
```

Before: 2.005 ms.

## Fuse depthwise conv and SiLU gating into up-projection epilogue; retune attention pipelining

The up-projection GEMM now runs over both batches at once and applies the causal width-3 conv and SiLU gating in its epilogue. Neighbouring rows are fetched with DPP lane shifts, and the edge rows of each 64-row chunk go to a small float scratch buffer that a follow-up pass uses to finish the first two rows of each chunk. This removes the bf16 U intermediate round trip and the separate per-batch conv passes and barriers. Attention is also reworked: QK^T register prefetch depth, double-buffered PV transposed reads, a split of K/V prefetch between wave groups, more LDS, and MLA_NQR changes from 8 to 4. Probe macros for repeating the attention phases are added but off by default.

```diff
diff --git a/kernel.hip b/kernel.hip
--- a/kernel.hip
+++ b/kernel.hip
@@ -159,6 +159,51 @@
                 for (int bj = 0; bj < 2; ++bj) *(u32x4*)(U + row * 5632 + bj * HALF + cw) = pack8(acc[ai][bj][m][0] * rs, acc[ai][bj][m][1] * rs);
                 asm volatile("" ::: "memory");
             }
+    }
+};
+template <int CTRL> __device__ __forceinline__ float dppmov(float old, float src) {
+    return __builtin_bit_cast(float, __builtin_amdgcn_update_dpp(__builtin_bit_cast(int, old), __builtin_bit_cast(int, src), CTRL, 0xf, 0xf, false)); }
+template <int CTRL> __device__ __forceinline__ f32x4 dppmov4(f32x4 old, f32x4 src) { f32x4 r; r[0] = dppmov<CTRL>(old[0], src[0]); r[1] = dppmov<CTRL>(old[1], src[1]); r[2] = dppmov<CTRL>(old[2], src[2]); r[3] = dppmov<CTRL>(old[3], src[3]); return r; }
+struct EpiUpConv {
+    static constexpr bool PERM = true, AFTER_DRAIN = false;
+    bf16_t* ACT; float* EDGE; const float* ssq; const float* conv_w; const float* conv_b;
+    __device__ __forceinline__ void operator()(const f32x4 (&acc)[2][2][4][2], const Unit& u, int wr, int wc, int fr, int fq) const {
+        const int row0 = u.pm * BM + wr * 64 + fr, pn = u.pn;
+        float rs[2][4];
+#pragma unroll
+        for (int ai = 0; ai < 2; ++ai)
+#pragma unroll
+            for (int m = 0; m < 4; ++m) rs[ai][m] = __builtin_amdgcn_rsqf(ssq[(unsigned)(row0 + ai * HALF + m * 16)] * (1.0f / 1024.0f) + RMS_EPS);
+#pragma unroll
+        for (int n = 0; n < 2; ++n) {
+            const int ct = wc * 32 + 8 * fq + 4 * n;
+            const unsigned ch = (unsigned)(pn * 128 + ct);
+            const f32x4 wg0 = *(const f32x4*)(conv_w + ch), wg1 = *(const f32x4*)(conv_w + 5632u + ch), wg2 = *(const f32x4*)(conv_w + 11264u + ch), bg = *(const f32x4*)(conv_b + ch);
+            const f32x4 wv0 = *(const f32x4*)(conv_w + 2816u + ch), wv1 = *(const f32x4*)(conv_w + 5632u + 2816u + ch), wv2 = *(const f32x4*)(conv_w + 11264u + 2816u + ch), bv = *(const f32x4*)(conv_b + 2816u + ch);
+#pragma unroll
+            for (int ai = 0; ai < 2; ++ai) {
+                f32x4 pg = {0.f, 0.f, 0.f, 0.f}, pv = {0.f, 0.f, 0.f, 0.f};
+                const unsigned chunk = (unsigned)(u.pm * 4 + ai * 2 + wr);
+                float* eb = EDGE + ((size_t)(chunk * 22u + (unsigned)pn) * 4u) * 256u + ct;
+#pragma unroll
+                for (int m = 0; m < 4; ++m) {
+                    const f32x4 cg = acc[ai][0][m][n] * rs[ai][m], cv = acc[ai][1][m][n] * rs[ai][m];
+                    const f32x4 bg1 = dppmov4<0x121>(cg, pg), bg2 = dppmov4<0x122>(cg, pg), bv1 = dppmov4<0x121>(cv, pv), bv2 = dppmov4<0x122>(cv, pv);
+                    const f32x4 g1 = dppmov4<0x111>(bg1, cg), g2 = dppmov4<0x112>(bg2, cg), v1 = dppmov4<0x111>(bv1, cv), v2 = dppmov4<0x112>(bv2, cv);
+                    const f32x4 gs = wg0 * g2 + wg1 * g1 + wg2 * cg + bg, vs = wv0 * v2 + wv1 * v1 + wv2 * cv + bv;
+                    f32x4 r;
+#pragma unroll
+                    for (int i = 0; i < 4; ++i) r[i] = gs[i] * __builtin_amdgcn_rcpf(1.f + __builtin_amdgcn_exp2f(-gs[i] * LOG2E)) * vs[i];
+                    const unsigned row = (unsigned)(row0 + ai * HALF + m * 16);
+                    if (m == 0) { if (fr >= 2) *(u32x2*)(ACT + row * 2816u + ch) = pack4(r);
+                                  else { *(f32x4*)(eb + fr * 256) = cg; *(f32x4*)(eb + fr * 256 + 128) = cv; } }
+                    else *(u32x2*)(ACT + row * 2816u + ch) = pack4(r);
+                    if (m == 3) { if (fr >= 14) { *(f32x4*)(eb + (fr - 12) * 256) = cg; *(f32x4*)(eb + (fr - 12) * 256 + 128) = cv; } }
+                    pg = cg; pv = cv;
+                }
+                asm volatile("" ::: "memory");
+            }
+        }
     }
 };
 struct EpiDown {
@@ -396,29 +441,50 @@
         const char* kb[4];
 #pragma unroll
         for (int dd = 0; dd < 4; ++dd) kb[dd] = K_lds + KB * SHM_K + kswz(r32, (dd * 16 + hi * 8) * 2);
-#pragma unroll
-        for (int d0 = 0; d0 < ND; ++d0) { const char* a = kb[d0 & 3] + (d0 >> 2) * 128;
-            if (ND > 8 && (d0 & 3) == 0 && d0 > 0) SBAR();
-            bf16x8 b0 = *reinterpret_cast<const bf16x8*>(a);
-            bf16x8 b1 = *reinterpret_cast<const bf16x8*>(a + 32 * KROW);
-            bf16x8 qf;
-            if (d0 < NQR) qf = qr[d0 < NQR ? d0 : 0]; else qf = *reinterpret_cast<const bf16x8*>(qlw + (((2 * (d0 - NQR) + hi) * 16) ^ ((r32 & 7) << 4)));
-            p0 = __builtin_amdgcn_mfma_f32_32x32x16_bf16(b0, qf, p0, 0, 0, 0);
-            p1 = __builtin_amdgcn_mfma_f32_32x32x16_bf16(b1, qf, p1, 0, 0, 0); }
+        constexpr int PD = (ND < 4) ? ND : 4;
+        bf16x8 rk0[PD], rk1[PD], rq[PD];
+#define QK_LOAD(d0_, s_) do { const char* a_ = kb[(d0_) & 3] + ((d0_) >> 2) * 128; \
+            rk0[s_] = *reinterpret_cast<const bf16x8*>(a_); rk1[s_] = *reinterpret_cast<const bf16x8*>(a_ + 32 * KROW); \
+            if ((d0_) >= NQR) rq[s_] = *reinterpret_cast<const bf16x8*>(qlw + (((2 * ((d0_) - NQR) + hi) * 16) ^ ((r32 & 7) << 4))); } while (0)
+#pragma unroll
+        for (int d0 = 0; d0 < PD; ++d0) QK_LOAD(d0, d0);
+#pragma unroll
+        for (int d0 = 0; d0 < ND; ++d0) {
+            SBAR();
+            const bf16x8 qf = (d0 < NQR) ? qr[d0 < NQR ? d0 : 0] : rq[d0 % PD];
+            p0 = __builtin_amdgcn_mfma_f32_32x32x16_bf16(rk0[d0 % PD], qf, p0, 0, 0, 0);
+            p1 = __builtin_amdgcn_mfma_f32_32x32x16_bf16(rk1[d0 % PD], qf, p1, 0, 0, 0);
+            SBAR();
+            if (d0 + PD < ND) QK_LOAD(d0 + PD, d0 % PD);
+        }
+#undef QK_LOAD
     }
     template <int VB>
     static __device__ __forceinline__ void pv_tile(f32x16* o, int vb0, bf16x8 pa0, bf16x8 pa1, bf16x8 pa2, bf16x8 pa3, bool act) {
         if (SK && !act) return;
 #define TRRD(dst, off) asm volatile("ds_read_b64_tr_b16 %0, %1 offset:%2" : "=&v"(dst) : "v"(vb0), "i"(off) : "memory")
-#define PV_D0(d0) do { s16x4 l0, l1, l2, l3, h0, h1, h2, h3; constexpr int b_ = VB * SHM_V + (d0) * 512; \
-        TRRD(l0, b_); TRRD(h0, b_ + HF_STR); TRRD(l1, b_ + KS_STR); TRRD(h1, b_ + KS_STR + HF_STR); TRRD(l2, b_ + 2 * KS_STR); TRRD(h2, b_ + 2 * KS_STR + HF_STR); TRRD(l3, b_ + 3 * KS_STR); TRRD(h3, b_ + 3 * KS_STR + HF_STR); \
-        asm volatile("s_waitcnt lgkmcnt(0)" ::: "memory"); SBAR(); \
-        o[d0] = __builtin_amdgcn_mfma_f32_32x32x16_bf16(pa0, (bf16x8){l0[0], l0[1], l0[2], l0[3], h0[0], h0[1], h0[2], h0[3]}, o[d0], 0, 0, 0);   \
-        o[d0] = __builtin_amdgcn_mfma_f32_32x32x16_bf16(pa1, (bf16x8){l1[0], l1[1], l1[2], l1[3], h1[0], h1[1], h1[2], h1[3]}, o[d0], 0, 0, 0);   \
-        o[d0] = __builtin_amdgcn_mfma_f32_32x32x16_bf16(pa2, (bf16x8){l2[0], l2[1], l2[2], l2[3], h2[0], h2[1], h2[2], h2[3]}, o[d0], 0, 0, 0);   \
-        o[d0] = __builtin_amdgcn_mfma_f32_32x32x16_bf16(pa3, (bf16x8){l3[0], l3[1], l3[2], l3[3], h3[0], h3[1], h3[2], h3[3]}, o[d0], 0, 0, 0); } while (0)
-        PV_D0(0); PV_D0(1); if constexpr (NDV == 4) { PV_D0(2); PV_D0(3); }
-#undef PV_D0
+#define PV_RD(d0, L, H) do { constexpr int b_ = VB * SHM_V + (d0) * 512; \
+        TRRD(L[0], b_); TRRD(H[0], b_ + HF_STR); TRRD(L[1], b_ + KS_STR); TRRD(H[1], b_ + KS_STR + HF_STR); TRRD(L[2], b_ + 2 * KS_STR); TRRD(H[2], b_ + 2 * KS_STR + HF_STR); TRRD(L[3], b_ + 3 * KS_STR); TRRD(H[3], b_ + 3 * KS_STR + HF_STR); } while (0)
+#define PV_MM(d0, L, H) do { \
+        o[d0] = __builtin_amdgcn_mfma_f32_32x32x16_bf16(pa0, (bf16x8){L[0][0], L[0][1], L[0][2], L[0][3], H[0][0], H[0][1], H[0][2], H[0][3]}, o[d0], 0, 0, 0);   \
+        o[d0] = __builtin_amdgcn_mfma_f32_32x32x16_bf16(pa1, (bf16x8){L[1][0], L[1][1], L[1][2], L[1][3], H[1][0], H[1][1], H[1][2], H[1][3]}, o[d0], 0, 0, 0);   \
+        o[d0] = __builtin_amdgcn_mfma_f32_32x32x16_bf16(pa2, (bf16x8){L[2][0], L[2][1], L[2][2], L[2][3], H[2][0], H[2][1], H[2][2], H[2][3]}, o[d0], 0, 0, 0);   \
+        o[d0] = __builtin_amdgcn_mfma_f32_32x32x16_bf16(pa3, (bf16x8){L[3][0], L[3][1], L[3][2], L[3][3], H[3][0], H[3][1], H[3][2], H[3][3]}, o[d0], 0, 0, 0); } while (0)
+#define LGK_WAIT(n) do { asm volatile("s_waitcnt lgkmcnt(%0)" :: "i"(n) : "memory"); SBAR(); } while (0)
+        s16x4 la[4], ha[4], lb[4], hb[4];
+        SBAR();
+        PV_RD(0, la, ha); PV_RD(1, lb, hb); LGK_WAIT(8); PV_MM(0, la, ha); SBAR();
+        if constexpr (NDV == 4) {
+            PV_RD(2, la, ha); LGK_WAIT(8); PV_MM(1, lb, hb); SBAR();
+            PV_RD(3, lb, hb); LGK_WAIT(8); PV_MM(2, la, ha); SBAR();
+            LGK_WAIT(0); PV_MM(3, lb, hb);
+        } else {
+            LGK_WAIT(0); PV_MM(1, lb, hb);
+        }
+        SBAR();
+#undef LGK_WAIT
+#undef PV_MM
+#undef PV_RD
 #undef TRRD
     }
 
@@ -458,14 +524,22 @@
         QLOAD(cur); QLDS_FILL(cur);
         if (SWA) { if (tid < 256) ((float*)(lds + OFF_TBL))[tid] = tid < 128 ? cur.bias[tid] : 0.f; }
         SLOAD_H(Kh, Vh, KBASE(0)); VMW(); SWRITE_H(0);
+        const int grp = wid >> 2;
+        if (grp == 1 && NT > 1) { SLOAD_H(Kh, Vh, KBASE(1)); }
         __syncthreads();
+        if (grp == 1) __syncthreads();
         for (int t = 0; t < NT; ++t) {
             const int bo = t & 1;
             f32x16 p0, p1; float mn, alpha; bf16x8 pa0, pa1, pa2, pa3;
             const bool act = ACT(t);
-            if (t + 1 < NT) { SLOAD_H(Kh, Vh, KBASE(t + 1)); }
+            if (grp == 0 && t + 1 < NT) { SLOAD_H(Kh, Vh, KBASE(t + 1)); }
             SBAR();
             if (bo == 0) qkt<0>(p0, p1, K_lds, r32, hi, S.qr, qlw, act); else qkt<1>(p0, p1, K_lds, r32, hi, S.qr, qlw, act);
+            SBAR();
+            if (grp == 1 && t + 1 < NT) { VMW(); if (bo == 0) { SWRITE_H(1); } else { SWRITE_H(0); } }
+            __syncthreads();
+            if (grp == 1 && t + 2 < NT) { SLOAD_H(Kh, Vh, KBASE(t + 2)); }
+            SBAR();
             { const int kb_ = KBASE(t);
               if (!SK || act) { if (SWA) bias_tile(p0, p1, qm - kb_, tb);
                   if (kb_ + KVBLK - 1 > qlo || kb_ <= qlo + QBLK - 1 - W) mask_tile(p0, p1, qm - kb_, (unsigned)W); } }
@@ -478,9 +552,10 @@
             finishSM(p0, p1, alpha, l_reg, pa0, pa1, pa2, pa3); SBAR();
             if (bo == 0) pv_tile<0>(o, vb0, pa0, pa1, pa2, pa3, act); else pv_tile<1>(o, vb0, pa0, pa1, pa2, pa3, act);
             SBAR();
-            if (t + 1 < NT) { VMW(); if (bo == 0) { SWRITE_H(1); } else { SWRITE_H(0); } }
+            if (grp == 0 && t + 1 < NT) { VMW(); if (bo == 0) { SWRITE_H(1); } else { SWRITE_H(0); } }
             __syncthreads();
         }
+        if (grp == 0) __syncthreads();
         if (hi == 0) li_l[r32] = l_reg; asm volatile("s_waitcnt lgkmcnt(0)" ::: "memory");
         float rli[16];
 #pragma unroll
@@ -512,8 +587,17 @@
 constexpr int BATCH = 2, SEQ = 16384, DM = 1024, MTOK = BATCH * SEQ;
 constexpr int IN_COLS = 1216, IN_N = 1280, QB_N = 768, KVB_N = 1024, QL = 256, KVL = 128, DFF = 2816, UP_N = 5632;
 constexpr float LOG2E_F = 1.4426950408889634f;
+#ifndef PROBE_MLA_REPS
+#define PROBE_MLA_REPS 1
+#endif
+#ifndef PROBE_SWA_REPS
+#define PROBE_SWA_REPS 1
+#endif
+#ifndef UP_ALIGN
+#define UP_ALIGN true
+#endif
 #ifndef MLA_NQR
-#define MLA_NQR 8
+#define MLA_NQR 4
 #endif
 
 constexpr size_t MiB = 1u << 20;
@@ -525,9 +609,10 @@
 constexpr size_t WS_QA = 98 * MiB, WS_KA = 130 * MiB, WS_VA = 138 * MiB, WS_CQ = 146 * MiB, WS_CKV = 162 * MiB, WS_QB = 170 * MiB, WS_KB = 218 * MiB, WS_VB = 266 * MiB, WS_MIX = 298 * MiB;
 constexpr size_t WS_ACT = 98 * MiB;
 constexpr size_t WS_U = 274 * MiB;
+constexpr size_t WS_EDGE = 274 * MiB;
 constexpr size_t WS_END = 450 * MiB;
 
-constexpr int RING_BYTES = 131072, LDS_BYTES = 147456;
+constexpr int RING_BYTES = 131072, LDS_BYTES = 163840;
 
 #define GAS __attribute__((address_space(1)))
 #define LAS __attribute__((address_space(3)))
@@ -548,7 +633,7 @@
 typedef GAS unsigned gu32;
 #define RLX_AGENT __ATOMIC_RELAXED, __HIP_MEMORY_SCOPE_AGENT
 constexpr size_t WS_BAR = 768 * 1024;
-constexpr int MISC_OFF = 147456 - 64;
+constexpr int MISC_OFF = 163840 - 64;
 #define XB_TMO      128
 #define XB_XCNT(j)  (256  + 64 * (j))
 #define XB_XSUB(j)  (1280 + 64 * (j))
@@ -684,6 +769,7 @@
 #define P_MIX ((bf16*)(ws + WS_MIX))
 #define P_ACT ((bf16*)(ws + WS_ACT))
 #define P_U ((bf16*)(ws + WS_U))
+#define P_EDGE ((float*)(ws + WS_EDGE))
 
 __global__ void __launch_bounds__(NWAVES * 64, 2) hymba_fwd(Args args) {
     extern __shared__ __attribute__((aligned(16))) unsigned char lds[];
@@ -772,7 +858,7 @@
     {
         PTRS(); bf16* QBb = P_QB; bf16* KBb = P_KB; bf16* VBb = P_VB; bf16* MIX = P_MIX;
         using BB = att::Body<192, 128, 768, 768, 512, 1024, false, MLA_NQR>;
-        static_assert(BB::LDS_BYTES <= RING_BYTES, "attention LDS");
+        static_assert(BB::LDS_BYTES <= MISC_OFF, "attention LDS");
         constexpr int NQB = SEQ / 256, NIT = BATCH * 4 * (NQB / 2);
         for (int L = vcu; L < NIT; L += G)
             for (int pass = 0; pass < 2; ++pass) {
@@ -783,6 +869,24 @@
                 BB::block(r, SEQ, SEQ, (char*)lds, wave);
             }
     }
+#endif
+#if PROBE_MLA_REPS == 2
+#ifndef NO_MLA
+    {
+        PTRS(); bf16* QBb = P_QB; bf16* KBb = P_KB; bf16* VBb = P_VB; bf16* MIX = P_MIX;
+        using BB = att::Body<192, 128, 768, 768, 512, 1024, false, MLA_NQR>;
+        static_assert(BB::LDS_BYTES <= MISC_OFF, "attention LDS");
+        constexpr int NQB = SEQ / 256, NIT = BATCH * 4 * (NQB / 2);
+        for (int L = vcu; L < NIT; L += G)
+            for (int pass = 0; pass < 2; ++pass) {
+                const int bh = L / (NQB / 2), xq = L % (NQB / 2), b = bh >> 2, h = bh & 3, qb = pass ? NQB - 1 - xq : xq;
+                BB::Ref r; const size_t row0 = (size_t)b * SEQ;
+                r.Q = QBb + (row0 + (size_t)qb * 256) * 768 + 192 * h; r.K = KBb + row0 * 768 + 192 * h; r.V = VBb + row0 * 512 + 128 * h;
+                r.O = MIX + (row0 + (size_t)qb * 256) * 1024 + 512 + 128 * h; r.P0 = qb * 256; r.bias = nullptr; r.sink = 0.f;
+                BB::block(r, SEQ, SEQ, (char*)lds, wave);
+            }
+    }
+#endif
 #endif
 #ifndef NO_SWA
     {
@@ -798,6 +902,22 @@
         }
     }
 #endif
+#if PROBE_SWA_REPS == 2
+#ifndef NO_SWA
+    {
+        PTRS(); bf16* QA = P_QA; bf16* KA = P_KA; bf16* VA = P_VA; bf16* MIX = P_MIX; const float* bias2 = P_BIAS2; const float* sinks = A_->in[5];
+        using BA = att::Body<64, 64, 512, 128, 128, 1024, true, 4>;
+        constexpr int NQB = SEQ / 256, NIT = BATCH * 8 * NQB;
+        for (int L = vcu; L < NIT; L += G) {
+            const int bh = L / NQB, qb = L % NQB, b = bh >> 3, h = bh & 7;
+            BA::Ref r; const size_t row0 = (size_t)b * SEQ;
+            r.Q = QA + (row0 + (size_t)qb * 256) * 512 + 64 * h; r.K = KA + row0 * 128 + 64 * (h >> 2); r.V = VA + row0 * 128 + 64 * (h >> 2);
+            r.O = MIX + (row0 + (size_t)qb * 256) * 1024 + 64 * h; r.P0 = qb * 256; r.bias = bias2 + 128 * h; r.sink = sinks[h] * LOG2E_F;
+            BA::block(r, SEQ, 128, (char*)lds, wave);
+        }
+    }
+#endif
+#endif
     GRID_BAR();
 
     }
@@ -841,125 +961,32 @@
 #endif
 #ifndef NO_P6
     {   GEO();
-    { constexpr int b = 0;
-        {
-            PTRS();
-            pg8::Gemm g{P_H0 + (size_t)b * SEQ * DM, P_W_UP_T, SEQ, UP_N, DM}; pg8::StaticOrder S; S.init(SEQ, UP_N, G, bx);
-            pg8::EpiUp E{P_U, SSQ2 + (size_t)b * SEQ};
-            pg8::gemm_phase<pg8::EpiUp, pg8::StaticOrder, true, true>((LAS unsigned char*)lds, g, S, E, wave);
+    {
+        PTRS();
+        pg8::Gemm g{P_H0, P_W_UP_T, MTOK, UP_N, DM}; pg8::StaticOrder S; S.init(MTOK, UP_N, G, bx);
+        pg8::EpiUpConv E{P_ACT, P_EDGE, SSQ2, A_->in[15], A_->in[16]};
+        pg8::gemm_phase<pg8::EpiUpConv, pg8::StaticOrder, UP_ALIGN, true>((LAS unsigned char*)lds, g, S, E, wave);
+    }
+    GRID_BAR();
+    {
+        PTRS(); const float* EDGE = P_EDGE; bf16* ACT = P_ACT; const float* conv_w = A_->in[15]; const float* conv_b = A_->in[16];
+        LANE_NOW(lane); const int gt = gw * 64 + lane;
+        for (int it = gt; it < (MTOK / 64) * DFF; it += NGT) {
+            const int chunk = it / DFF, j = it - chunk * DFF, pn = j >> 7, col = j & 127;
+            const float* e1 = EDGE + ((size_t)(chunk * 22 + pn) * 4) * 256 + col;
+            float gm2 = 0.f, gm1 = 0.f, vm2 = 0.f, vm1 = 0.f;
+            if ((chunk & (SEQ / 64 - 1)) != 0) { const float* e0 = e1 - (size_t)22 * 4 * 256; gm2 = e0[2 * 256]; gm1 = e0[3 * 256]; vm2 = e0[2 * 256 + 128]; vm1 = e0[3 * 256 + 128]; }
+            const float g0 = e1[0], g1 = e1[256], v0 = e1[128], v1 = e1[256 + 128];
+            const float wg0 = conv_w[j], wg1 = conv_w[UP_N + j], wg2 = conv_w[2 * UP_N + j], bg = conv_b[j];
+            const float wv0 = conv_w[DFF + j], wv1 = conv_w[UP_N + DFF + j], wv2 = conv_w[2 * UP_N + DFF + j], bv = conv_b[DFF + j];
+            const float ga = wg0 * gm2 + wg1 * gm1 + wg2 * g0 + bg, va = wv0 * vm2 + wv1 * vm1 + wv2 * v0 + bv;
+            const float gb = wg0 * gm1 + wg1 * g0 + wg2 * g1 + bg, vb = wv0 * vm1 + wv1 * v0 + wv2 * v1 + bv;
+            const float ra = ga * __builtin_amdgcn_rcpf(1.f + __builtin_amdgcn_exp2f(-ga * LOG2E_F)) * va;
+            const float rb = gb * __builtin_amdgcn_rcpf(1.f + __builtin_amdgcn_exp2f(-gb * LOG2E_F)) * vb;
+            ACT[(size_t)(chunk * 64) * DFF + j] = (bf16)f2bf(ra); ACT[(size_t)(chunk * 64 + 1) * DFF + j] = (bf16)f2bf(rb);
         }
-        GRID_BAR();
-#ifndef NO_CONV
-        {
-            constexpr int NCG = DFF / 8, RCH = 64, NRC = SEQ / RCH;
-            PTRS(); const bf16* U = P_U; bf16* ACT = P_ACT; const float* conv_w = A_->in[15]; const float* conv_b = A_->in[16];
-            LANE_NOW(lane); const int gt = gw * 64 + lane;
-            for (int task = gt; task < NCG * NRC; task += NGT) {
-                const int cgi = task % NCG, rc = task / NCG, j0 = cgi * 8, t0 = rc * RCH;
-                const int ug = 256 * (j0 >> 7) + (j0 & 127);
-                float wg[3][8], wv[3][8], bg[8], bv[8];
-                { const GAS f32x4* cwp = (const GAS f32x4*)conv_w + (j0 >> 2); const GAS f32x4* cbp = (const GAS f32x4*)conv_b + (j0 >> 2);
-#pragma unroll
-                for (int k = 0; k < 3; ++k) { const f32x4 a0 = cwp[k * (UP_N / 4)], a1 = cwp[k * (UP_N / 4) + 1], c0 = cwp[k * (UP_N / 4) + DFF / 4], c1 = cwp[k * (UP_N / 4) + DFF / 4 + 1];
-#pragma unroll
-                    for (int e = 0; e < 4; ++e) { wg[k][e] = a0[e]; wg[k][4 + e] = a1[e]; wv[k][e] = c0[e]; wv[k][4 + e] = c1[e]; } }
-                const f32x4 a0 = cbp[0], a1 = cbp[1], c0 = cbp[DFF / 4], c1 = cbp[DFF / 4 + 1];
-#pragma unroll
-                for (int e = 0; e < 4; ++e) { bg[e] = a0[e]; bg[4 + e] = a1[e]; bv[e] = c0[e]; bv[4 + e] = c1[e]; } }
-                float g2[8], g1[8], v2[8], v1[8];
-#pragma unroll
-                for (int e = 0; e < 8; ++e) { g2[e] = 0.f; g1[e] = 0.f; v2[e] = 0.f; v1[e] = 0.f; }
-                if (t0 > 0) {
-                    const v4u a2 = *(const GAS v4u*)(U + (size_t)(t0 - 2) * UP_N + ug), a1 = *(const GAS v4u*)(U + (size_t)(t0 - 1) * UP_N + ug);
-                    const v4u c2 = *(const GAS v4u*)(U + (size_t)(t0 - 2) * UP_N + ug + 128), c1 = *(const GAS v4u*)(U + (size_t)(t0 - 1) * UP_N + ug + 128);
-                    const unsigned A2[4] = {a2.x, a2.y, a2.z, a2.w}, A1[4] = {a1.x, a1.y, a1.z, a1.w}, C2[4] = {c2.x, c2.y, c2.z, c2.w}, C1[4] = {c1.x, c1.y, c1.z, c1.w};
-#pragma unroll
-                    for (int e = 0; e < 4; ++e) { g2[2 * e] = __builtin_bit_cast(float, A2[e] << 16); g2[2 * e + 1] = __builtin_bit_cast(float, A2[e] & 0xffff0000u);
-                        g1[2 * e] = __builtin_bit_cast(float, A1[e] << 16); g1[2 * e + 1] = __builtin_bit_cast(float, A1[e] & 0xffff0000u);
-                        v2[2 * e] = __builtin_bit_cast(float, C2[e] << 16); v2[2 * e + 1] = __builtin_bit_cast(float, C2[e] & 0xffff0000u);
-                        v1[2 * e] = __builtin_bit_cast(float, C1[e] << 16); v1[2 * e + 1] = __builtin_bit_cast(float, C1[e] & 0xffff0000u); }
-                }
-                for (int t = t0; t < t0 + RCH; ++t) {
-                    const v4u a0 = *(const GAS v4u*)(U + (size_t)t * UP_N + ug), c0 = *(const GAS v4u*)(U + (size_t)t * UP_N + ug + 128);
-                    const unsigned A0[4] = {a0.x, a0.y, a0.z, a0.w}, C0[4] = {c0.x, c0.y, c0.z, c0.w};
-                    float g0[8], v0[8], r[8];
-#pragma unroll
-                    for (int e = 0; e < 4; ++e) { g0[2 * e] = __builtin_bit_cast(float, A0[e] << 16); g0[2 * e + 1] = __builtin_bit_cast(float, A0[e] & 0xffff0000u);
-                        v0[2 * e] = __builtin_bit_cast(float, C0[e] << 16); v0[2 * e + 1] = __builtin_bit_cast(float, C0[e] & 0xffff0000u); }
-#pragma unroll
-                    for (int e = 0; e < 8; ++e) {
-                        const float gg = wg[0][e] * g2[e] + wg[1][e] * g1[e] + wg[2][e] * g0[e] + bg[e];
-                        const float vv = wv[0][e] * v2[e] + wv[1][e] * v1[e] + wv[2][e] * v0[e] + bv[e];
-                        r[e] = gg * __builtin_amdgcn_rcpf(1.f + __builtin_amdgcn_exp2f(-gg * LOG2E_F)) * vv;
-                        g2[e] = g1[e]; g1[e] = g0[e]; v2[e] = v1[e]; v1[e] = v0[e];
-                    }
-                    *(GAS v4u*)(ACT + ((size_t)b * SEQ + t) * DFF + j0) = (v4u){pk2(r[0], r[1]), pk2(r[2], r[3]), pk2(r[4], r[5]), pk2(r[6], r[7])};
-                }
-            }
-        }
-#endif
-        GRID_BAR();
-    }
-    { constexpr int b = 1;
-        {
-            PTRS();
-            pg8::Gemm g{P_H0 + (size_t)b * SEQ * DM, P_W_UP_T, SEQ, UP_N, DM}; pg8::StaticOrder S; S.init(SEQ, UP_N, G, bx);
-            pg8::EpiUp E{P_U, SSQ2 + (size_t)b * SEQ};
-            pg8::gemm_phase<pg8::EpiUp, pg8::StaticOrder, true, true>((LAS unsigned char*)lds, g, S, E, wave);
-        }
-        GRID_BAR();
-#ifndef NO_CONV
-        {
-            constexpr int NCG = DFF / 8, RCH = 64, NRC = SEQ / RCH;
-            PTRS(); const bf16* U = P_U; bf16* ACT = P_ACT; const float* conv_w = A_->in[15]; const float* conv_b = A_->in[16];
-            LANE_NOW(lane); const int gt = gw * 64 + lane;
-            for (int task = gt; task < NCG * NRC; task += NGT) {
-                const int cgi = task % NCG, rc = task / NCG, j0 = cgi * 8, t0 = rc * RCH;
-                const int ug = 256 * (j0 >> 7) + (j0 & 127);
-                float wg[3][8], wv[3][8], bg[8], bv[8];
-                { const GAS f32x4* cwp = (const GAS f32x4*)conv_w + (j0 >> 2); const GAS f32x4* cbp = (const GAS f32x4*)conv_b + (j0 >> 2);
-#pragma unroll
-                for (int k = 0; k < 3; ++k) { const f32x4 a0 = cwp[k * (UP_N / 4)], a1 = cwp[k * (UP_N / 4) + 1], c0 = cwp[k * (UP_N / 4) + DFF / 4], c1 = cwp[k * (UP_N / 4) + DFF / 4 + 1];
-#pragma unroll
-                    for (int e = 0; e < 4; ++e) { wg[k][e] = a0[e]; wg[k][4 + e] = a1[e]; wv[k][e] = c0[e]; wv[k][4 + e] = c1[e]; } }
-                const f32x4 a0 = cbp[0], a1 = cbp[1], c0 = cbp[DFF / 4], c1 = cbp[DFF / 4 + 1];
-#pragma unroll
-                for (int e = 0; e < 4; ++e) { bg[e] = a0[e]; bg[4 + e] = a1[e]; bv[e] = c0[e]; bv[4 + e] = c1[e]; } }
-                float g2[8], g1[8], v2[8], v1[8];
-#pragma unroll
-                for (int e = 0; e < 8; ++e) { g2[e] = 0.f; g1[e] = 0.f; v2[e] = 0.f; v1[e] = 0.f; }
-                if (t0 > 0) {
-                    const v4u a2 = *(const GAS v4u*)(U + (size_t)(t0 - 2) * UP_N + ug), a1 = *(const GAS v4u*)(U + (size_t)(t0 - 1) * UP_N + ug);
-                    const v4u c2 = *(const GAS v4u*)(U + (size_t)(t0 - 2) * UP_N + ug + 128), c1 = *(const GAS v4u*)(U + (size_t)(t0 - 1) * UP_N + ug + 128);
-                    const unsigned A2[4] = {a2.x, a2.y, a2.z, a2.w}, A1[4] = {a1.x, a1.y, a1.z, a1.w}, C2[4] = {c2.x, c2.y, c2.z, c2.w}, C1[4] = {c1.x, c1.y, c1.z, c1.w};
-#pragma unroll
-                    for (int e = 0; e < 4; ++e) { g2[2 * e] = __builtin_bit_cast(float, A2[e] << 16); g2[2 * e + 1] = __builtin_bit_cast(float, A2[e] & 0xffff0000u);
-                        g1[2 * e] = __builtin_bit_cast(float, A1[e] << 16); g1[2 * e + 1] = __builtin_bit_cast(float, A1[e] & 0xffff0000u);
-                        v2[2 * e] = __builtin_bit_cast(float, C2[e] << 16); v2[2 * e + 1] = __builtin_bit_cast(float, C2[e] & 0xffff0000u);
-                        v1[2 * e] = __builtin_bit_cast(float, C1[e] << 16); v1[2 * e + 1] = __builtin_bit_cast(float, C1[e] & 0xffff0000u); }
-                }
-                for (int t = t0; t < t0 + RCH; ++t) {
-                    const v4u a0 = *(const GAS v4u*)(U + (size_t)t * UP_N + ug), c0 = *(const GAS v4u*)(U + (size_t)t * UP_N + ug + 128);
-                    const unsigned A0[4] = {a0.x, a0.y, a0.z, a0.w}, C0[4] = {c0.x, c0.y, c0.z, c0.w};
-                    float g0[8], v0[8], r[8];
-#pragma unroll
-                    for (int e = 0; e < 4; ++e) { g0[2 * e] = __builtin_bit_cast(float, A0[e] << 16); g0[2 * e + 1] = __builtin_bit_cast(float, A0[e] & 0xffff0000u);
-                        v0[2 * e] = __builtin_bit_cast(float, C0[e] << 16); v0[2 * e + 1] = __builtin_bit_cast(float, C0[e] & 0xffff0000u); }
-#pragma unroll
-                    for (int e = 0; e < 8; ++e) {
-                        const float gg = wg[0][e] * g2[e] + wg[1][e] * g1[e] + wg[2][e] * g0[e] + bg[e];
-                        const float vv = wv[0][e] * v2[e] + wv[1][e] * v1[e] + wv[2][e] * v0[e] + bv[e];
-                        r[e] = gg * __builtin_amdgcn_rcpf(1.f + __builtin_amdgcn_exp2f(-gg * LOG2E_F)) * vv;
-                        g2[e] = g1[e]; g1[e] = g0[e]; v2[e] = v1[e]; v1[e] = v0[e];
-                    }
-                    *(GAS v4u*)(ACT + ((size_t)b * SEQ + t) * DFF + j0) = (v4u){pk2(r[0], r[1]), pk2(r[2], r[3]), pk2(r[4], r[5]), pk2(r[6], r[7])};
-                }
-            }
-        }
-#endif
-        GRID_BAR();
-    }
-
+    }
+    GRID_BAR();
     }
 #endif
 #ifndef NO_P7
```

Result: faster. 1.885 ms (-6.0%).
